# Kernel optimization log

Measured on AMD Instinct MI355X. Metric: run time of the kernel, lower is better.

## Reference

```python
"""Hybrid streaming encoder trunk (HGRN2 / GLA interleaved, macaron SwiGLU, DeepNorm post-LN, memory cross-attention): one inference step serving two request groups with the same weights.

Per layer i (DEPTH layers; token mixer = HGRN2 for even i, GLA for odd i):
  x <- LN(ALPHA*x + 0.5*SwiGLU_a(x))
  [mixer heads | memory-query heads] = split(x @ W_in_i)   (one combined input projection)
  x <- LN(ALPHA*x + concat(mixer_out, memory_attention_out) @ W_out_i)   (one output projection)
  x <- LN(ALPHA*x + 0.5*SwiGLU_b(x))
Both mixers are per-token causal gated linear recurrences S_t = diag(a_t) S_{t-1} + k_t v_t^T, o_t = S_t^T q_t,
evaluated in blocks of CHUNK frames with exact intra-block causal masking.

Inputs:
  x_prompt    (BATCH, SEQ, D_MODEL)          first frames of BATCH new streams (positions 0..SEQ-1)
  x_sample    (DEC_BATCH, DEC_SEQ, D_MODEL)  next frames of DEC_BATCH running streams (positions PAST_LEN..)
  mem_prompt  (BATCH, MEM_TOKENS, D_MODEL)   memory tokens of the prompt group
  cache_mem_k (DEPTH, DEC_BATCH, MEM_TOKENS, MEM_HEADS, MEM_HEAD_DIM)  cached memory keys (sample group)
  cache_mem_v (DEPTH, DEC_BATCH, MEM_TOKENS, MEM_HEADS, MEM_HEAD_DIM)  cached memory values
  state_hgrn  (N_HGRN_LAYERS, DEC_BATCH, HGRN_HEADS, HGRN_HEAD_DIM, HGRN_HEAD_DIM)  HGRN2 states
  state_gla   (N_GLA_LAYERS, DEC_BATCH, GLA_HEADS, GLA_KEY_DIM, GLA_VAL_DIM)       GLA states
  then the weights.
Returns the tuple
  (y_prompt (BATCH, SEQ, D_MODEL),
   y_sample (DEC_BATCH, DEC_SEQ, D_MODEL),
   state_hgrn_prompt (N_HGRN_LAYERS, BATCH, HGRN_HEADS, HGRN_HEAD_DIM, HGRN_HEAD_DIM),
   state_gla_prompt  (N_GLA_LAYERS, BATCH, GLA_HEADS, GLA_KEY_DIM, GLA_VAL_DIM),
   mem_k_prompt (DEPTH, BATCH, MEM_TOKENS, MEM_HEADS, MEM_HEAD_DIM),
   mem_v_prompt (DEPTH, BATCH, MEM_TOKENS, MEM_HEADS, MEM_HEAD_DIM),
   state_hgrn_sample (N_HGRN_LAYERS, DEC_BATCH, HGRN_HEADS, HGRN_HEAD_DIM, HGRN_HEAD_DIM),
   state_gla_sample  (N_GLA_LAYERS, DEC_BATCH, GLA_HEADS, GLA_KEY_DIM, GLA_VAL_DIM))
"""
import jax, jax.numpy as jnp
from jax import lax

D_MODEL = 1024
BATCH = 8
SEQ = 8192
DEPTH = 4
DEC_BATCH = 16
DEC_SEQ = 64

CHUNK = 64
N_MIXERS = 2
N_HGRN_LAYERS = (DEPTH + N_MIXERS - 1) // N_MIXERS
N_GLA_LAYERS = DEPTH // N_MIXERS
HGRN_HEAD_DIM = 128
HGRN_HEADS = D_MODEL // HGRN_HEAD_DIM
HGRN_WIDTH = HGRN_HEADS * HGRN_HEAD_DIM
GLA_HEADS = 4
GLA_KEY_DIM = D_MODEL // (2 * GLA_HEADS)
GLA_VAL_DIM = D_MODEL // GLA_HEADS
GLA_GATE_RANK = 16
GLA_TAU = 16.0
MEM_TOKENS = 256
MEM_HEADS = 4
MEM_HEAD_DIM = 128
MEM_WIDTH = MEM_HEADS * MEM_HEAD_DIM
D_FF = 2816
ALPHA = (2.0 * DEPTH) ** 0.25
BETA = (8.0 * DEPTH) ** -0.25
LN_EPS = 1e-5
RMS_EPS = 1e-6
GATE_CLAMP = 1.0 - 1e-6
HGRN_SPLITS = (HGRN_WIDTH, 2 * HGRN_WIDTH, 3 * HGRN_WIDTH, 4 * HGRN_WIDTH)
HGRN_IN = 4 * HGRN_WIDTH + MEM_WIDTH
HGRN_MIX_WIDTH = HGRN_WIDTH + MEM_WIDTH
GLA_QK = GLA_HEADS * GLA_KEY_DIM
GLA_V = GLA_HEADS * GLA_VAL_DIM
GLA_SPLITS = (GLA_QK, 2 * GLA_QK, 2 * GLA_QK + GLA_V, 2 * GLA_QK + 2 * GLA_V, 2 * GLA_QK + 2 * GLA_V + GLA_GATE_RANK)
GLA_IN = 2 * GLA_QK + 2 * GLA_V + GLA_GATE_RANK + MEM_WIDTH
GLA_MIX_WIDTH = GLA_V + MEM_WIDTH


def layer_norm(x, gain, bias):
    xf = x.astype(jnp.float32)
    mu = jnp.mean(xf, axis=-1, keepdims=True)
    var = jnp.mean(jnp.square(xf - mu), axis=-1, keepdims=True)
    return ((xf - mu) * lax.rsqrt(var + LN_EPS) * gain + bias).astype(x.dtype)


def swiglu(x, w_gate, w_up, w_down):
    return (jax.nn.silu(x @ w_gate) * (x @ w_up)) @ w_down


def gated_linear_attention(q, k, v, log_a, s0):
    """Per-token causal recurrence S_t = diag(exp(log_a_t)) S_{t-1} + k_t v_t^T, o_t = S_t^T q_t.
    q, k, log_a: (B, L, H, K); v: (B, L, H, V); s0: (B, H, K, V). Evaluated block by block
    (blocks of CHUNK frames), exact intra-block causal masking with stable pairwise decays."""
    B, L, H, K = q.shape
    V = v.shape[-1]
    C = min(CHUNK, L)
    N = L // C
    f32 = jnp.float32

    def chunks(t):
        return t.astype(f32).reshape(B, N, C, H, t.shape[-1]).swapaxes(0, 1)

    causal = jnp.tril(jnp.ones((C, C), dtype=bool))[None, :, :, None, None]

    def step(s, blk):
        qc, kc, vc, gc = blk
        b = jnp.cumsum(gc, axis=1)
        diff = b[:, :, None] - b[:, None]
        decay = jnp.where(causal, jnp.exp(jnp.minimum(diff, 0.0)), 0.0)
        scores = jnp.einsum('bthk,btshk,bshk->bhts', qc, decay, kc)
        o = (jnp.einsum('bhts,bshv->bthv', scores, vc)
             + jnp.einsum('bthk,bhkv->bthv', qc * jnp.exp(b), s))
        b_last = b[:, -1]
        s = (jnp.exp(b_last)[..., None] * s
             + jnp.einsum('bshk,bshv->bhkv', kc * jnp.exp(b_last[:, None] - b), vc))
        return s, o

    s_final, o = lax.scan(step, s0.astype(f32), (chunks(q), chunks(k), chunks(v), chunks(log_a)))
    return o.swapaxes(0, 1).reshape(B, L, H, V), s_final.astype(s0.dtype)


def head_rmsnorm_gate(o, gain, gate, dtype):
    B, L, H, V = o.shape
    o = o * lax.rsqrt(jnp.mean(o * o, axis=-1, keepdims=True) + RMS_EPS)
    return (o.reshape(B, L, H * V) * gain * jax.nn.silu(gate.astype(jnp.float32))).astype(dtype)


def hgrn2_mixer(x, w_in, lower_bound, norm_gain, s0):
    B, L, _ = x.shape
    q, f, i, g, xq = jnp.split(x @ w_in, HGRN_SPLITS, axis=-1)
    heads = lambda t: t.reshape(B, L, HGRN_HEADS, HGRN_HEAD_DIM)
    f32 = f.astype(jnp.float32)
    k = (1.0 - lower_bound) * jax.nn.sigmoid(-f32)
    log_f = jnp.log1p(-jnp.minimum(k, GATE_CLAMP))
    q = jax.nn.silu(q) * HGRN_HEAD_DIM ** -0.5
    o, s = gated_linear_attention(heads(q), heads(k), heads(i), heads(log_f), s0)
    return head_rmsnorm_gate(o, norm_gain, g, x.dtype), xq, s


def gla_mixer(x, w_in, w_gate2, b_gate, norm_gain, s0):
    B, L, _ = x.shape
    q, k, v, r, ga, xq = jnp.split(x @ w_in, GLA_SPLITS, axis=-1)
    heads_k = lambda t: t.reshape(B, L, GLA_HEADS, GLA_KEY_DIM)
    log_a = jax.nn.log_sigmoid((ga @ w_gate2 + b_gate).astype(jnp.float32)) / GLA_TAU
    o, s = gated_linear_attention(heads_k(q) * GLA_KEY_DIM ** -0.5, heads_k(k),
                                  v.reshape(B, L, GLA_HEADS, GLA_VAL_DIM), heads_k(log_a), s0)
    return head_rmsnorm_gate(o, norm_gain, r, x.dtype), xq, s


def memory_attention(xq, mem_k, mem_v):
    B, L, _ = xq.shape
    q = xq.reshape(B, L, MEM_HEADS, MEM_HEAD_DIM)
    s = jnp.einsum('blhd,bmhd->bhlm', q, mem_k).astype(jnp.float32) * MEM_HEAD_DIM ** -0.5
    p = jax.nn.softmax(s, axis=-1).astype(mem_v.dtype)
    return jnp.einsum('bhlm,bmhd->blhd', p, mem_v).reshape(B, L, MEM_WIDTH)


def run_trunk(x, mem_k, mem_v, s_hgrn, s_gla, ffn_w_gate, ffn_w_up, ffn_w_down, ln_gain, ln_bias,
              hgrn_w_in, hgrn_lb_logits, hgrn_norm, hgrn_w_out,
              gla_w_in, gla_w_gate2, gla_b_gate, gla_norm, gla_w_out):
    sm = jax.nn.softmax(hgrn_lb_logits.astype(jnp.float32), axis=0)
    lower_bounds = jnp.cumsum(sm, axis=0) - sm[0]
    new_h, new_g = [], []
    for layer in range(DEPTH):
        x = layer_norm(ALPHA * x + 0.5 * swiglu(x, ffn_w_gate[layer, 0], ffn_w_up[layer, 0], ffn_w_down[layer, 0]),
                       ln_gain[layer, 0], ln_bias[layer, 0])
        j = layer // N_MIXERS
        if layer % N_MIXERS == 0:
            mix, xq, s = hgrn2_mixer(x, hgrn_w_in[j], lower_bounds[j], hgrn_norm[j], s_hgrn[j])
            w_out = hgrn_w_out[j]
            new_h.append(s)
        else:
            mix, xq, s = gla_mixer(x, gla_w_in[j], gla_w_gate2[j], gla_b_gate[j], gla_norm[j], s_gla[j])
            w_out = gla_w_out[j]
            new_g.append(s)
        xo = memory_attention(xq, mem_k[layer], mem_v[layer])
        x = layer_norm(ALPHA * x + jnp.concatenate([mix, xo], axis=-1) @ w_out,
                       ln_gain[layer, 1], ln_bias[layer, 1])
        x = layer_norm(ALPHA * x + 0.5 * swiglu(x, ffn_w_gate[layer, 1], ffn_w_up[layer, 1], ffn_w_down[layer, 1]),
                       ln_gain[layer, 2], ln_bias[layer, 2])
    return x, jnp.stack(new_h), jnp.stack(new_g)


def setup_inputs(seed: int = 0) -> dict:
    key = jax.random.key(seed)
    ks = jax.random.split(key, 26)
    nrm = lambda k, shape, scale: jax.random.normal(k, shape, jnp.float32) * scale
    d = D_MODEL
    hgrn_col_scale = jnp.concatenate([jnp.ones((2 * HGRN_WIDTH,)), BETA * jnp.ones((HGRN_WIDTH,)),
                                      jnp.ones((HGRN_WIDTH + MEM_WIDTH,))])
    gla_col_scale = jnp.concatenate([jnp.ones((2 * GLA_QK,)), BETA * jnp.ones((GLA_V,)),
                                     jnp.ones((GLA_V + GLA_GATE_RANK + MEM_WIDTH,))])
    return {
        'x_prompt': nrm(ks[0], (BATCH, SEQ, d), 1.0),
        'x_sample': nrm(ks[1], (DEC_BATCH, DEC_SEQ, d), 1.0),
        'mem_prompt': nrm(ks[2], (BATCH, MEM_TOKENS, d), 1.0),
        'cache_mem_k': nrm(ks[3], (DEPTH, DEC_BATCH, MEM_TOKENS, MEM_HEADS, MEM_HEAD_DIM), 1.0),
        'cache_mem_v': nrm(ks[4], (DEPTH, DEC_BATCH, MEM_TOKENS, MEM_HEADS, MEM_HEAD_DIM), BETA),
        'state_hgrn': nrm(ks[5], (N_HGRN_LAYERS, DEC_BATCH, HGRN_HEADS, HGRN_HEAD_DIM, HGRN_HEAD_DIM), 0.5),
        'state_gla': nrm(ks[6], (N_GLA_LAYERS, DEC_BATCH, GLA_HEADS, GLA_KEY_DIM, GLA_VAL_DIM), 1.0),
        'ffn_w_gate': nrm(ks[7], (DEPTH, 2, d, D_FF), d ** -0.5),
        'ffn_w_up': nrm(ks[8], (DEPTH, 2, d, D_FF), d ** -0.5),
        'ffn_w_down': nrm(ks[9], (DEPTH, 2, D_FF, d), BETA * D_FF ** -0.5),
        'ln_gain': 1.0 + nrm(ks[10], (DEPTH, 3, d), 0.02),
        'ln_bias': nrm(ks[11], (DEPTH, 3, d), 0.02),
        'hgrn_w_in': nrm(ks[12], (N_HGRN_LAYERS, d, HGRN_IN), d ** -0.5) * hgrn_col_scale,
        'hgrn_lb_logits': nrm(ks[13], (N_HGRN_LAYERS, HGRN_WIDTH), 0.5),
        'hgrn_norm': 1.0 + nrm(ks[14], (N_HGRN_LAYERS, HGRN_WIDTH), 0.02),
        'hgrn_w_out': nrm(ks[15], (N_HGRN_LAYERS, HGRN_MIX_WIDTH, d), BETA * HGRN_MIX_WIDTH ** -0.5),
        'gla_w_in': nrm(ks[16], (N_GLA_LAYERS, d, GLA_IN), d ** -0.5) * gla_col_scale,
        'gla_w_gate2': nrm(ks[17], (N_GLA_LAYERS, GLA_GATE_RANK, GLA_QK), GLA_GATE_RANK ** -0.5),
        'gla_b_gate': nrm(ks[18], (N_GLA_LAYERS, GLA_QK), 0.1),
        'gla_norm': 1.0 + nrm(ks[19], (N_GLA_LAYERS, GLA_V), 0.02),
        'gla_w_out': nrm(ks[20], (N_GLA_LAYERS, GLA_MIX_WIDTH, d), BETA * GLA_MIX_WIDTH ** -0.5),
        'mem_w_k': nrm(ks[21], (DEPTH, d, MEM_WIDTH), d ** -0.5),
        'mem_w_v': nrm(ks[22], (DEPTH, d, MEM_WIDTH), BETA * d ** -0.5),
    }


def reference(x_prompt, x_sample, mem_prompt, cache_mem_k, cache_mem_v, state_hgrn, state_gla,
              ffn_w_gate, ffn_w_up, ffn_w_down, ln_gain, ln_bias,
              hgrn_w_in, hgrn_lb_logits, hgrn_norm, hgrn_w_out,
              gla_w_in, gla_w_gate2, gla_b_gate, gla_norm, gla_w_out, mem_w_k, mem_w_v):
    weights = (ffn_w_gate, ffn_w_up, ffn_w_down, ln_gain, ln_bias,
               hgrn_w_in, hgrn_lb_logits, hgrn_norm, hgrn_w_out,
               gla_w_in, gla_w_gate2, gla_b_gate, gla_norm, gla_w_out)
    b = x_prompt.shape[0]
    mem_k_prompt = jnp.einsum('bmd,ldc->lbmc', mem_prompt, mem_w_k).reshape(DEPTH, b, MEM_TOKENS, MEM_HEADS, MEM_HEAD_DIM)
    mem_v_prompt = jnp.einsum('bmd,ldc->lbmc', mem_prompt, mem_w_v).reshape(DEPTH, b, MEM_TOKENS, MEM_HEADS, MEM_HEAD_DIM)
    zeros_h = jnp.zeros((N_HGRN_LAYERS, b, HGRN_HEADS, HGRN_HEAD_DIM, HGRN_HEAD_DIM), x_prompt.dtype)
    zeros_g = jnp.zeros((N_GLA_LAYERS, b, GLA_HEADS, GLA_KEY_DIM, GLA_VAL_DIM), x_prompt.dtype)
    y_prompt, state_hgrn_prompt, state_gla_prompt = run_trunk(
        x_prompt, mem_k_prompt, mem_v_prompt, zeros_h, zeros_g, *weights)
    y_sample, state_hgrn_sample, state_gla_sample = run_trunk(
        x_sample, cache_mem_k, cache_mem_v, state_hgrn, state_gla, *weights)
    return (y_prompt, y_sample, state_hgrn_prompt, state_gla_prompt, mem_k_prompt, mem_v_prompt,
            state_hgrn_sample, state_gla_sample)
```

## Files before the change

### kernel.hip

```cpp
#include <hip/hip_runtime.h>
#include <hip/hip_cooperative_groups.h>
#include <cstdio>
namespace cg = cooperative_groups;

#ifndef ONE_LAUNCH
#define ONE_LAUNCH 1
#endif

#define LAS __attribute__((address_space(3)))
typedef unsigned short bf16_t;
typedef short bf16x8 __attribute__((ext_vector_type(8)));
typedef float f32x4 __attribute__((ext_vector_type(4)));
typedef float f32x2 __attribute__((ext_vector_type(2)));
typedef unsigned u32x4 __attribute__((ext_vector_type(4)));
typedef unsigned u32x2 __attribute__((ext_vector_type(2)));
typedef __bf16 nbf2 __attribute__((ext_vector_type(2)));

constexpr int D = 1024, MP = 65536, MS = 1024, MROWS = MP + MS, FF = 2816;
constexpr int HG_LD = 4608, GL_LD = 4096;
constexpr float ALPHA = 1.6817928305074292f;
constexpr int NTHR = 512;
constexpr int LDS_BYTES = 132 * 1024;

constexpr size_t O_Y = 0;
constexpr size_t O_SHP = (size_t)MROWS * D;
constexpr size_t O_SGP = O_SHP + 2u * 8 * 8 * 128 * 128;
constexpr size_t O_MK = O_SGP + 2u * 8 * 4 * 128 * 256;
constexpr size_t O_MV = O_MK + 4u * 2048 * 512;
constexpr size_t O_SHS = O_MV + 4u * 2048 * 512;
constexpr size_t O_SGS = O_SHS + 2u * 16 * 8 * 128 * 128;

constexpr size_t WS_WGU = 0;
constexpr size_t WS_WD = WS_WGU + 8ull * 5632 * 1024 * 2;
constexpr size_t WS_HWIN = WS_WD + 8ull * 1024 * 2816 * 2;
constexpr size_t WS_GWIN = WS_HWIN + 2ull * 4608 * 1024 * 2;
constexpr size_t WS_WOUT = WS_GWIN + 2ull * 4096 * 1024 * 2;
constexpr size_t WS_MEMW = WS_WOUT + 4ull * 1024 * 1536 * 2;
constexpr size_t WS_MEMP = WS_MEMW + 4096ull * 1024 * 2;
constexpr size_t WS_MKB = WS_MEMP + 2048ull * 1024 * 2;
constexpr size_t WS_MVB = WS_MKB + 4ull * 2048 * 512 * 2;
constexpr size_t WS_CKB = WS_MVB + 4ull * 2048 * 512 * 2;
constexpr size_t WS_CVB = WS_CKB + 4ull * 4096 * 512 * 2;
constexpr size_t WS_XN = WS_CVB + 4ull * 4096 * 512 * 2;
constexpr size_t WS_PROJ = WS_XN + (size_t)MROWS * 1024 * 2;
constexpr size_t WS_VEC = WS_PROJ + (size_t)MROWS * 4608 * 2;
constexpr size_t WS_BAR = WS_VEC + 3ull * (MROWS / 64) * 1024 * 4;
constexpr size_t WS_END = WS_BAR + 16384;

struct Params {
    const float* in[23];
    float* out;
    unsigned char* ws;
    int ph_lo, ph_hi;
};

__device__ __forceinline__ unsigned pk2(float lo, float hi) { f32x2 v = {lo, hi}; nbf2 b = __builtin_convertvector(v, nbf2); return __builtin_bit_cast(unsigned, b); }
__device__ __forceinline__ float bflo(unsigned u) { return __uint_as_float(u << 16); }
__device__ __forceinline__ float bfhi(unsigned u) { return __uint_as_float(u & 0xffff0000u); }
__device__ __forceinline__ bf16_t f2bf(float f) { unsigned u = pk2(f, 0.f); return (bf16_t)(u & 0xffffu); }
__device__ __forceinline__ float sigmoidf_(float x) { return 1.0f / (1.0f + __expf(-x)); }
__device__ __forceinline__ int ltid() { int t = threadIdx.x; asm volatile("" : "+v"(t)); return t; }
__device__ __forceinline__ int lbid() { int t = blockIdx.x; asm volatile("" : "+s"(t)); return t; }
#define MFMA16(a, b, c) __builtin_amdgcn_mfma_f32_16x16x32_bf16((a), (b), (c), 0, 0, 0)

constexpr int BM = 256, BK = 64, HALF = 128, HTB = HALF * BK * 2, NXCD = 8, WGM = 8;
__device__ __forceinline__ int lds_byte(int r, int c) { const int st = (r >> 4) * 2 + (c >> 5), rr = r & 15, cc = c & 31, ob = rr * 64 + cc * 2; return st * 1024 + (ob ^ (((ob >> 9) & 1) << 5)); }
__device__ __forceinline__ void stage_rc(int b, int& R, int& C) { const int st = b / 1024, sb = b % 1024, swz = sb ^ (((sb >> 9) & 1) << 5); R = (st >> 1) * 16 + swz / 64; C = (st & 1) * 32 + (swz % 64) / 2; }
__device__ __forceinline__ int perm32(int rho) { const int n = rho >> 4, i = rho & 15; return 8 * (i >> 2) + 4 * n + (i & 3); }

struct Unit { int pm, pn; };
struct StaticOrder {
    int nM, nN, nwg, G, c;
    __device__ __forceinline__ void init(int M, int N, int G_, int c_) { nM = M / BM; nN = N / BM; nwg = nM * nN; G = G_; c = c_; }
    __device__ __forceinline__ bool next(int i, Unit& u) const {
        const long L = (long)i * G + c; if (L >= nwg) return false;
        int wgid = (int)L; { const int q = nwg / NXCD, r = nwg % NXCD, xcd = wgid % NXCD, off = wgid / NXCD; wgid = (xcd < r ? xcd * (q + 1) : r * (q + 1) + (xcd - r) * q) + off; }
        const int nig = WGM * nN, gid = wgid / nig, fm = gid * WGM, gsz = (nM - fm) < WGM ? (nM - fm) : WGM;
        u.pm = fm + ((wgid % nig) % gsz); u.pn = (wgid % nig) / gsz; return true;
    }
};

enum { EPI_SWIGLU = 0, EPI_BF16 = 1, EPI_RES = 2, EPI_MEMKV = 3 };
struct Epi { int mode; bf16_t* ob; int ldo; float* xf; float scale; float* mk_out; float* mv_out; bf16_t* mkb; bf16_t* mvb; };

template <int MODE> __device__ __forceinline__ void gemm_epilogue(const f32x4 (&acc)[2][2][4][2], const Unit& u, int wr, int wc, int fr, int fq, const Epi& E) {
    const int row0 = u.pm * BM + wr * 64 + fr;
    if constexpr (MODE == EPI_SWIGLU) {
        const int col0 = u.pn * 128 + wc * 32 + 8 * fq;
#pragma unroll
        for (int ai = 0; ai < 2; ++ai)
#pragma unroll
            for (int m = 0; m < 4; ++m) {
                bf16_t* rowp = E.ob + (size_t)(row0 + ai * HALF + m * 16) * E.ldo + col0;
                float h[8];
#pragma unroll
                for (int n = 0; n < 2; ++n)
#pragma unroll
                    for (int j = 0; j < 4; ++j) { const float g = acc[ai][0][m][n][j], up = acc[ai][1][m][n][j]; h[n * 4 + j] = g * up * __builtin_amdgcn_rcpf(1.0f + __expf(-g)); }
                u32x4 w; w.x = pk2(h[0], h[1]); w.y = pk2(h[2], h[3]); w.z = pk2(h[4], h[5]); w.w = pk2(h[6], h[7]);
                *(u32x4*)rowp = w;
            }
    } else if constexpr (MODE == EPI_BF16) {
        const int col0 = u.pn * BM + wc * 32 + 8 * fq;
#pragma unroll
        for (int ai = 0; ai < 2; ++ai)
#pragma unroll
            for (int m = 0; m < 4; ++m) {
                bf16_t* rowp = E.ob + (size_t)(row0 + ai * HALF + m * 16) * E.ldo + col0;
#pragma unroll
                for (int bj = 0; bj < 2; ++bj) {
                    const f32x4 v0 = acc[ai][bj][m][0], v1 = acc[ai][bj][m][1];
                    u32x4 w; w.x = pk2(v0[0], v0[1]); w.y = pk2(v0[2], v0[3]); w.z = pk2(v1[0], v1[1]); w.w = pk2(v1[2], v1[3]);
                    *(u32x4*)(rowp + bj * HALF) = w;
                }
            }
    } else if constexpr (MODE == EPI_RES) {
        const int col0 = u.pn * BM + wc * 32 + 4 * fq;
#pragma unroll
        for (int ai = 0; ai < 2; ++ai)
#pragma unroll
            for (int m = 0; m < 4; ++m) {
                float* rowp = E.xf + (size_t)(row0 + ai * HALF + m * 16) * D + col0;
#pragma unroll
                for (int bj = 0; bj < 2; ++bj)
#pragma unroll
                    for (int n = 0; n < 2; ++n) { f32x4 x = *(const f32x4*)(rowp + bj * HALF + n * 16); x = x * ALPHA + acc[ai][bj][m][n] * E.scale; *(f32x4*)(rowp + bj * HALF + n * 16) = x; }
                asm volatile("" ::: "memory");
            }
    } else {
        const int colt = u.pn * BM; const int l = colt >> 10, kv = (colt >> 9) & 1, cc0 = (colt & 511) + wc * 32 + 4 * fq;
        float* of = (kv ? E.mv_out : E.mk_out) + (size_t)l * 2048 * 512;
        bf16_t* ob = (kv ? E.mvb : E.mkb) + (size_t)l * 2048 * 512;
#pragma unroll
        for (int ai = 0; ai < 2; ++ai)
#pragma unroll
            for (int m = 0; m < 4; ++m) {
                const size_t ro = (size_t)(row0 + ai * HALF + m * 16) * 512 + cc0;
#pragma unroll
                for (int bj = 0; bj < 2; ++bj)
#pragma unroll
                    for (int n = 0; n < 2; ++n) { const f32x4 v = acc[ai][bj][m][n]; *(f32x4*)(of + ro + bj * HALF + n * 16) = v; u32x2 w; w.x = pk2(v[0], v[1]); w.y = pk2(v[2], v[3]); *(u32x2*)(ob + ro + bj * HALF + n * 16) = w; }
            }
    }
}

template <int MODE> __device__ __forceinline__ void gemm_phase(LAS unsigned char* lds, const bf16_t* Ag, int lda, const bf16_t* Btg, int M, int N, int K, const Epi& E) {
    int tid_ = threadIdx.x; asm volatile("" : "+v"(tid_));
    const int tid = tid_, wid = __builtin_amdgcn_readfirstlane(tid >> 6), lane = tid & 63, wr = wid >> 2, wc = wid & 3, fr = lane & 15, fq = lane >> 4;
    const int nt = K / BK;
    constexpr bool PERM = (MODE == EPI_SWIGLU || MODE == EPI_BF16);
    StaticOrder S; S.init(M, N, (int)gridDim.x, lbid());
    unsigned voffA[2], voffB[2];
#pragma unroll
    for (int i = 0; i < 2; ++i) { int R, C; stage_rc(tid * 16 + i * 8192, R, C); const int Rb = PERM ? ((R & ~31) + perm32(R & 31)) : R;
        voffA[i] = (unsigned)(R * lda + C) * 2u; voffB[i] = (unsigned)(Rb * K + C) * 2u; }
    const size_t kstep = (size_t)(BK * 2);
    const size_t hstepA = (size_t)HALF * lda * 2, hstepB = (size_t)HALF * K * 2;
    const size_t tstepA = 2 * hstepA, tstepB = 2 * hstepB;
    const unsigned ldsw = (unsigned)wid * 1024u;
    const int aoff = lds_byte(wr * 64 + fr, fq * 8), boff = lds_byte(wc * 32 + fr, fq * 8);
#define PG8_SA(b, h) (((b) * 2 + (h)) * HTB)
#define PG8_SB(b, h) ((4 + (b) * 2 + (h)) * HTB)
#define PG8_STAGE(bufoff, gbase, voff) do { _Pragma("unroll") for (int _i = 0; _i < 2; ++_i) \
        __builtin_amdgcn_global_load_lds((const unsigned*)((const char*)(gbase) + (voff)[_i]), (LAS unsigned*)(lds + (bufoff) + ldsw + _i * 8192), 16, 0, 0); } while (0)
#define PG8_LDA(dst, b, h) do { _Pragma("unroll") for (int m = 0; m < 4; ++m) _Pragma("unroll") for (int k = 0; k < 2; ++k) dst[m][k] = *(const LAS bf16x8*)(lds + PG8_SA(b, h) + aoff + m * 2048 + k * 1024); } while (0)
#define PG8_LDB(dst, b, h) do { _Pragma("unroll") for (int n = 0; n < 2; ++n) _Pragma("unroll") for (int k = 0; k < 2; ++k) dst[n][k] = *(const LAS bf16x8*)(lds + PG8_SB(b, h) + boff + n * 2048 + k * 1024); } while (0)
#define PG8_MMA(ai, bj, At, Bt) do { __builtin_amdgcn_s_setprio(1); _Pragma("unroll") for (int m = 0; m < 4; ++m) _Pragma("unroll") for (int n = 0; n < 2; ++n) _Pragma("unroll") for (int k = 0; k < 2; ++k) \
        acc[ai][bj][m][n] = __builtin_amdgcn_mfma_f32_16x16x32_bf16(Bt[n][k], At[m][k], acc[ai][bj][m][n], 0, 0, 0); __builtin_amdgcn_s_setprio(0); } while (0)
#define PG8_WAIT_V(n) asm volatile("s_waitcnt vmcnt(" #n ")" ::: "memory")
#define PG8_WAIT_L(n) asm volatile("s_waitcnt lgkmcnt(" #n ")" ::: "memory")
#define PG8_BAR __builtin_amdgcn_s_barrier()
#define PG8_SCHED __builtin_amdgcn_sched_barrier(0)
    Unit cur, nxt; int ui = 0;
    if (!S.next(0, cur)) return;
    f32x4 acc[2][2][4][2];
#pragma unroll
    for (int a = 0; a < 2; ++a)
#pragma unroll
        for (int b = 0; b < 2; ++b)
#pragma unroll
            for (int m = 0; m < 4; ++m)
#pragma unroll
                for (int n = 0; n < 2; ++n) acc[a][b][m][n] = (f32x4){0.f, 0.f, 0.f, 0.f};
    bf16x8 At[4][2], B0[2][2], B1[2][2];
    const char* cA = (const char*)Ag + (size_t)cur.pm * tstepA; const char* cB = (const char*)Btg + (size_t)cur.pn * tstepB;
    PG8_STAGE(PG8_SB(0, 0), cB, voffB); PG8_STAGE(PG8_SA(0, 0), cA, voffA); PG8_STAGE(PG8_SB(0, 1), cB + hstepB, voffB); PG8_STAGE(PG8_SA(0, 1), cA + hstepA, voffA);
    if (wr == 1) PG8_BAR;
    PG8_WAIT_V(4); PG8_BAR;
    PG8_STAGE(PG8_SB(1, 0), cB + kstep, voffB); PG8_STAGE(PG8_SA(1, 0), cA + kstep, voffA); PG8_STAGE(PG8_SB(1, 1), cB + hstepB + kstep, voffB);
    PG8_WAIT_V(6); PG8_BAR;
    for (;;) {
        const bool has_next = S.next(ui + 1, nxt);
        const char* nA = has_next ? (const char*)Ag + (size_t)nxt.pm * tstepA : cA; const char* nB = has_next ? (const char*)Btg + (size_t)nxt.pn * tstepB : cB;
        for (int t = 0; t < nt; t += 2) {
            const bool last = (t == nt - 2);
            const char* a1 = cA + (size_t)(t + 1) * kstep;
            const char* a2 = last ? nA : cA + (size_t)(t + 2) * kstep; const char* b2 = last ? nB : cB + (size_t)(t + 2) * kstep;
            const char* a3 = a2 + kstep; const char* b3 = b2 + kstep;
            PG8_LDB(B0, 0, 0); PG8_SCHED; PG8_LDA(At, 0, 0); PG8_STAGE(PG8_SA(1, 1), a1 + hstepA, voffA);
            PG8_WAIT_L(8); PG8_BAR; PG8_WAIT_L(0); PG8_MMA(0, 0, At, B0); PG8_BAR; PG8_SCHED;
            PG8_LDB(B1, 0, 1); PG8_STAGE(PG8_SB(0, 0), b2, voffB);
            PG8_BAR; PG8_WAIT_L(0); PG8_MMA(0, 1, At, B1); PG8_BAR;
            PG8_LDA(At, 0, 1); PG8_STAGE(PG8_SA(0, 0), a2, voffA);
            PG8_BAR; PG8_WAIT_L(0); PG8_MMA(1, 0, At, B0); PG8_BAR; PG8_SCHED;
            PG8_STAGE(PG8_SB(0, 1), b2 + hstepB, voffB);
            PG8_WAIT_V(6); PG8_BAR; PG8_MMA(1, 1, At, B1); PG8_BAR;
            PG8_LDB(B0, 1, 0); PG8_SCHED; PG8_LDA(At, 1, 0); PG8_STAGE(PG8_SA(0, 1), a2 + hstepA, voffA);
            PG8_WAIT_L(8); PG8_BAR; PG8_WAIT_L(0); PG8_MMA(0, 0, At, B0); PG8_BAR; PG8_SCHED;
            PG8_LDB(B1, 1, 1); PG8_STAGE(PG8_SB(1, 0), b3, voffB);
            PG8_BAR; PG8_WAIT_L(0); PG8_MMA(0, 1, At, B1); PG8_BAR;
            PG8_LDA(At, 1, 1); PG8_STAGE(PG8_SA(1, 0), a3, voffA);
            PG8_BAR; PG8_WAIT_L(0); PG8_MMA(1, 0, At, B0); PG8_BAR; PG8_SCHED;
            PG8_STAGE(PG8_SB(1, 1), b3 + hstepB, voffB);
            PG8_WAIT_V(6); PG8_BAR; PG8_MMA(1, 1, At, B1); PG8_BAR;
        }
        gemm_epilogue<MODE>(acc, cur, wr, wc, fr, fq, E);
        if (!has_next) break;
#pragma unroll
        for (int a = 0; a < 2; ++a)
#pragma unroll
            for (int b = 0; b < 2; ++b)
#pragma unroll
                for (int m = 0; m < 4; ++m)
#pragma unroll
                    for (int n = 0; n < 2; ++n) acc[a][b][m][n] = (f32x4){0.f, 0.f, 0.f, 0.f};
        cur = nxt; cA = nA; cB = nB; ++ui;
    }
    PG8_WAIT_V(0);
    if (wr == 0) PG8_BAR;
    PG8_BAR;
#undef PG8_SA
#undef PG8_SB
#undef PG8_STAGE
#undef PG8_LDA
#undef PG8_LDB
#undef PG8_MMA
#undef PG8_WAIT_V
#undef PG8_WAIT_L
#undef PG8_BAR
#undef PG8_SCHED
}

__device__ __forceinline__ void transpose_job(LAS unsigned char* lds, const float* src, int ld, int K, int c0, int ncols, bf16_t* dst, int rowmode, int drow0) {
    LAS float* tile = (LAS float*)lds;
    int tid_ = threadIdx.x; asm volatile("" : "+v"(tid_)); const int tid = tid_;
    const int nkt = K / 64, nct = ncols / 64, ntiles = nkt * nct;
    for (int t = lbid(); t < ntiles; t += gridDim.x) {
        const int kt = t % nkt, ct = t / nkt;
        const int k0 = kt * 64, n0 = ct * 64;
        { const int kr = tid >> 4, c4 = (tid & 15) * 4;
#pragma unroll
          for (int rr = 0; rr < 64; rr += 32) { const f32x4 v = *(const f32x4*)(src + (size_t)(k0 + kr + rr) * ld + c0 + n0 + c4);
              tile[(kr + rr) * 65 + c4 + 0] = v[0]; tile[(kr + rr) * 65 + c4 + 1] = v[1]; tile[(kr + rr) * 65 + c4 + 2] = v[2]; tile[(kr + rr) * 65 + c4 + 3] = v[3]; } }
        __syncthreads();
        { const int n = tid >> 3, k8 = (tid & 7) * 8; float v[8];
#pragma unroll
          for (int i = 0; i < 8; ++i) v[i] = tile[(k8 + i) * 65 + n];
          const int c = c0 + n0 + n; int drow;
          if (rowmode == 0) drow = drow0 + c; else drow = 256 * (c >> 7) + (c & 127) + (rowmode == 2 ? 128 : 0);
          u32x4 w; w.x = pk2(v[0], v[1]); w.y = pk2(v[2], v[3]); w.z = pk2(v[4], v[5]); w.w = pk2(v[6], v[7]);
          *(u32x4*)(dst + (size_t)drow * K + k0 + k8) = w; }
        __syncthreads();
    }
}
__device__ __forceinline__ void convert_job(const float* src, bf16_t* dst, float* dstf, size_t n) {
    const size_t nv = n / 8;
    for (size_t i = (size_t)lbid() * NTHR + ltid(); i < nv; i += (size_t)gridDim.x * NTHR) {
        const f32x4 a = *(const f32x4*)(src + i * 8), b = *(const f32x4*)(src + i * 8 + 4);
        u32x4 w; w.x = pk2(a[0], a[1]); w.y = pk2(a[2], a[3]); w.z = pk2(b[0], b[1]); w.w = pk2(b[2], b[3]);
        *(u32x4*)(dst + i * 8) = w;
        if (dstf) { *(f32x4*)(dstf + i * 8) = a; *(f32x4*)(dstf + i * 8 + 4) = b; }
    }
}
__device__ __forceinline__ void prep_phase(LAS unsigned char* lds, const Params& p) {
    unsigned char* ws = p.ws;
    for (int jb = 0; jb < 52; ++jb) {
        const float* src; int ld, K, c0, ncols, rowmode, drow0; bf16_t* dst;
        if (jb < 24) { const int lf = jb / 3, t = jb % 3;
            if (t < 2) { src = (t == 0 ? p.in[7] : p.in[8]) + (size_t)lf * 1024 * FF; ld = FF; K = 1024; c0 = 0; ncols = FF; dst = (bf16_t*)(ws + WS_WGU) + (size_t)lf * 5632 * 1024; rowmode = 1 + t; drow0 = 0; }
            else { src = p.in[9] + (size_t)lf * FF * 1024; ld = 1024; K = FF; c0 = 0; ncols = 1024; dst = (bf16_t*)(ws + WS_WD) + (size_t)lf * 1024 * FF; rowmode = 0; drow0 = 0; }
        } else if (jb < 44) { const int j = (jb - 24) / 10, t = (jb - 24) % 10; rowmode = 0; K = 1024;
            if (t < 4) {
                src = p.in[12] + (size_t)j * 1024 * 4608; ld = 4608; dst = (bf16_t*)(ws + WS_HWIN) + (size_t)j * 4608 * 1024;
                c0 = t == 0 ? 0 : (t == 1 ? 3072 : (t == 2 ? 2048 : 4096)); ncols = t == 0 ? 2048 : (t == 3 ? 512 : 1024); drow0 = (t == 0 ? 0 : (t == 1 ? 2048 : (t == 2 ? 3072 : 4096))) - c0;
            } else if (t < 8) {
                src = p.in[16] + (size_t)j * 1024 * 3600; ld = 3600; dst = (bf16_t*)(ws + WS_GWIN) + (size_t)j * 4096 * 1024; const int u = t - 4;
                c0 = u == 0 ? 0 : (u == 1 ? 2048 : (u == 2 ? 1024 : 3088)); ncols = u == 3 ? 512 : 1024; drow0 = (u == 0 ? 0 : (u == 1 ? 1536 : (u == 2 ? 2560 : 3584))) - c0;
            } else { src = (t == 8 ? p.in[15] : p.in[20]) + (size_t)j * 1536 * 1024; ld = 1024; K = 1536; c0 = 0; ncols = 1024; dst = (bf16_t*)(ws + WS_WOUT) + (size_t)(2 * j + (t - 8)) * 1024 * 1536; drow0 = 0; }
        } else { const int l = (jb - 44) >> 1, kv = (jb - 44) & 1; src = (kv ? p.in[22] : p.in[21]) + (size_t)l * 1024 * 512; ld = 512; K = 1024; c0 = 0; ncols = 512; dst = (bf16_t*)(ws + WS_MEMW); rowmode = 0; drow0 = l * 1024 + kv * 512; }
        transpose_job(lds, src, ld, K, c0, ncols, dst, rowmode, drow0);
    }
    for (int j = 0; j < 2; ++j) {
        const float* gs = p.in[16] + (size_t)j * 1024 * 3600; bf16_t* gd = (bf16_t*)(ws + WS_GWIN) + (size_t)j * 4096 * 1024;
        const float* w2 = p.in[17] + (size_t)j * 16 * 512;
        for (int i = lbid() * NTHR + ltid(); i < 512 * 1024; i += gridDim.x * NTHR) {
            const int c = i >> 10, kk = i & 1023; float sacc = 0.f;
#pragma unroll
            for (int r = 0; r < 16; ++r) sacc += gs[(size_t)kk * 3600 + 3072 + r] * w2[r * 512 + c];
            gd[(size_t)(1024 + c) * 1024 + kk] = f2bf(sacc);
        }
    }
    for (int jb = 0; jb < 5; ++jb) {
        const float* src; bf16_t* dst; float* dstf = nullptr; size_t n;
        if (jb == 0) { src = p.in[0]; dst = (bf16_t*)(ws + WS_XN); dstf = p.out + O_Y; n = (size_t)MP * D; }
        else if (jb == 1) { src = p.in[1]; dst = (bf16_t*)(ws + WS_XN) + (size_t)MP * D; dstf = p.out + O_Y + (size_t)MP * D; n = (size_t)MS * D; }
        else if (jb == 2) { src = p.in[2]; dst = (bf16_t*)(ws + WS_MEMP); n = (size_t)2048 * 1024; }
        else if (jb == 3) { src = p.in[3]; dst = (bf16_t*)(ws + WS_CKB); n = (size_t)4 * 4096 * 512; }
        else { src = p.in[4]; dst = (bf16_t*)(ws + WS_CVB); n = (size_t)4 * 4096 * 512; }
        convert_job(src, dst, dstf, n);
    }
}

__device__ __forceinline__ void ln_phase(float* x, bf16_t* xn, const float* gain, const float* bias) {
    int tid_ = threadIdx.x; asm volatile("" : "+v"(tid_));
    const int lane = tid_ & 63, wv = tid_ >> 6;
    f32x4 g[4], b[4];
#pragma unroll
    for (int i = 0; i < 4; ++i) { g[i] = *(const f32x4*)(gain + 4 * lane + 256 * i); b[i] = *(const f32x4*)(bias + 4 * lane + 256 * i); }
    for (int row = lbid() * 8 + wv; row < MROWS; row += gridDim.x * 8) {
        float* xr = x + (size_t)row * D; f32x4 v[4]; float s = 0.f;
#pragma unroll
        for (int i = 0; i < 4; ++i) { v[i] = *(const f32x4*)(xr + 4 * lane + 256 * i); s += (v[i][0] + v[i][1]) + (v[i][2] + v[i][3]); }
#pragma unroll
        for (int o = 32; o >= 1; o >>= 1) s += __shfl_xor(s, o);
        const float mu = s * (1.0f / 1024.0f); float q = 0.f;
#pragma unroll
        for (int i = 0; i < 4; ++i) { const f32x4 d = v[i] - mu; q += (d[0] * d[0] + d[1] * d[1]) + (d[2] * d[2] + d[3] * d[3]); }
#pragma unroll
        for (int o = 32; o >= 1; o >>= 1) q += __shfl_xor(q, o);
        const float rs = 1.0f / sqrtf(q * (1.0f / 1024.0f) + 1e-5f);
#pragma unroll
        for (int i = 0; i < 4; ++i) { const f32x4 o = (v[i] - mu) * rs * g[i] + b[i]; *(f32x4*)(xr + 4 * lane + 256 * i) = o;
            u32x2 w; w.x = pk2(o[0], o[1]); w.y = pk2(o[2], o[3]); *(u32x2*)(xn + (size_t)row * D + 4 * lane + 256 * i) = w; }
    }
}

__device__ __forceinline__ void headnorm_phase(bf16_t* proj, int ld, int ocol, int gcol, int lanes_per_head  , const float* gain) {
    int tid_ = threadIdx.x; asm volatile("" : "+v"(tid_));
    const int lane = tid_ & 63, wv = tid_ >> 6;
    float gn[2][8];
#pragma unroll
    for (int hh = 0; hh < 2; ++hh)
#pragma unroll
        for (int i = 0; i < 8; ++i) gn[hh][i] = gain[hh * 512 + 8 * lane + i];
    const float invn = lanes_per_head == 16 ? (1.0f / 128.0f) : (1.0f / 256.0f);
    for (int row = lbid() * 8 + wv; row < MROWS; row += gridDim.x * 8) {
        bf16_t* pr = proj + (size_t)row * ld;
#pragma unroll
        for (int hh = 0; hh < 2; ++hh) {
            const u32x4 ov = *(const u32x4*)(pr + ocol + hh * 512 + 8 * lane), gv = *(const u32x4*)(pr + gcol + hh * 512 + 8 * lane);
            float o[8], g[8];
#pragma unroll
            for (int i = 0; i < 4; ++i) { o[2 * i] = bflo(ov[i]); o[2 * i + 1] = bfhi(ov[i]); g[2 * i] = bflo(gv[i]); g[2 * i + 1] = bfhi(gv[i]); }
            float s = 0.f;
#pragma unroll
            for (int i = 0; i < 8; ++i) s += o[i] * o[i];
            s += __shfl_xor(s, 1); s += __shfl_xor(s, 2); s += __shfl_xor(s, 4); s += __shfl_xor(s, 8);
            if (lanes_per_head == 32) s += __shfl_xor(s, 16);
            const float rs = 1.0f / sqrtf(s * invn + 1e-6f);
            float r[8];
#pragma unroll
            for (int i = 0; i < 8; ++i) r[i] = o[i] * rs * gn[hh][i] * g[i] * sigmoidf_(g[i]);
            u32x4 w; w.x = pk2(r[0], r[1]); w.y = pk2(r[2], r[3]); w.z = pk2(r[4], r[5]); w.w = pk2(r[6], r[7]);
            *(u32x4*)(pr + ocol + hh * 512 + 8 * lane) = w;
        }
    }
}

constexpr int MP_G = 0, MP_T = 32768, MP_KTT = 34816, MP_END = MP_KTT + 128 * 72 * 2;
static_assert(MP_END <= 131072, "prepass LDS");

struct PrepArgs {
    bf16_t* proj; int ld; size_t row0; int qcol, kcol, gcol; int gla;
    const float* lb0; const float* lb1; int lbj; const float* bgate;
    bf16_t* ktb;
    float* em; float* el; float* elm;
};

__device__ __forceinline__ void mixprep_item(LAS unsigned char* lds, const PrepArgs& a) {
    int tid_ = threadIdx.x; asm volatile("" : "+v"(tid_));
    const int tid = tid_;
    LAS float* G = (LAS float*)(lds + MP_G); LAS float* T = (LAS float*)(lds + MP_T); LAS bf16_t* KTT = (LAS bf16_t*)(lds + MP_KTT);
    const int t0 = tid >> 4, cv = tid & 15, c8 = cv * 8;
    float cA[8], cB[8];
#pragma unroll
    for (int i = 0; i < 8; ++i) {
        if (a.gla) { cA[i] = a.bgate[c8 + i]; cB[i] = 0.f; }
        else { float lb = 0.f; if (a.lbj == 1) lb = sigmoidf_(a.lb1[c8 + i] - a.lb0[c8 + i]); cA[i] = lb; cB[i] = 1.0f - lb; }
    }
    const float qscale = 0.08838834764831845f;
    bf16_t* base = a.proj + a.row0 * a.ld;
    float qv[2][8], kv[2][8];
#pragma unroll
    for (int rr = 0; rr < 2; ++rr) {
        const bf16_t* rp = base + (size_t)(t0 + 32 * rr) * a.ld + c8;
        const u32x4 rq = *(const u32x4*)(rp + a.qcol), rk = *(const u32x4*)(rp + a.kcol);
        u32x4 rg = {0u, 0u, 0u, 0u}; if (a.gla) rg = *(const u32x4*)(rp + a.gcol);
        float gvv[8];
#pragma unroll
        for (int i = 0; i < 8; ++i) {
            const unsigned uq = rq[i >> 1], uk = rk[i >> 1], ug = rg[i >> 1];
            const float q = (i & 1) ? bfhi(uq) : bflo(uq), k = (i & 1) ? bfhi(uk) : bflo(uk);
            if (a.gla) {
                const float g = ((i & 1) ? bfhi(ug) : bflo(ug)) + cA[i];
                qv[rr][i] = q * qscale; kv[rr][i] = k;
                gvv[i] = (fminf(g, 0.f) - __logf(1.0f + __expf(-fabsf(g)))) * (1.0f / 16.0f);
            } else {
                qv[rr][i] = q * sigmoidf_(q) * qscale;
                const float e = __expf(-k), r = 1.0f / (1.0f + e);
                kv[rr][i] = cB[i] * e * r;
                gvv[i] = __logf(fmaxf(cA[i] + cB[i] * r, 1e-6f));
            }
        }
        LAS float* gp = G + (t0 + 32 * rr) * 128 + c8;
        *(LAS f32x4*)gp = (f32x4){gvv[0], gvv[1], gvv[2], gvv[3]}; *(LAS f32x4*)(gp + 4) = (f32x4){gvv[4], gvv[5], gvv[6], gvv[7]};
    }
    __syncthreads();
    { const int k = tid & 127, sg = tid >> 7; float run = 0.f;
#pragma unroll
      for (int i = 0; i < 16; ++i) { run += G[(16 * sg + i) * 128 + k]; G[(16 * sg + i) * 128 + k] = run; }
      T[sg * 128 + k] = run; }
    __syncthreads();
    {
        float tA[8], tB[8], tC[8], bmid[8], blast[8];
        { const f32x4 x0 = *(const LAS f32x4*)(T + c8), x1 = *(const LAS f32x4*)(T + c8 + 4), y0 = *(const LAS f32x4*)(T + 128 + c8), y1 = *(const LAS f32x4*)(T + 128 + c8 + 4),
              z0 = *(const LAS f32x4*)(T + 256 + c8), z1 = *(const LAS f32x4*)(T + 256 + c8 + 4);
          const f32x4 m0 = *(const LAS f32x4*)(G + 31 * 128 + c8), m1 = *(const LAS f32x4*)(G + 31 * 128 + c8 + 4), l0 = *(const LAS f32x4*)(G + 63 * 128 + c8), l1 = *(const LAS f32x4*)(G + 63 * 128 + c8 + 4);
#pragma unroll
          for (int i = 0; i < 4; ++i) { tA[i] = x0[i]; tA[4 + i] = x1[i]; tB[i] = x0[i] + y0[i]; tB[4 + i] = x1[i] + y1[i]; tC[i] = tB[i] + z0[i]; tC[4 + i] = tB[4 + i] + z1[i];
              bmid[i] = m0[i] + tA[i]; bmid[4 + i] = m1[i] + tA[4 + i]; blast[i] = l0[i] + tC[i]; blast[4 + i] = l1[i] + tC[4 + i]; } }
#pragma unroll
        for (int rr = 0; rr < 2; ++rr) {
            const int t = t0 + 32 * rr, sg = t >> 4;
            const f32x4 g0 = *(const LAS f32x4*)(G + t * 128 + c8), g1 = *(const LAS f32x4*)(G + t * 128 + c8 + 4);
            float qt[8], kt[8];
#pragma unroll
            for (int i = 0; i < 8; ++i) {
                const float off = sg == 0 ? 0.f : (sg == 1 ? tA[i] : (sg == 2 ? tB[i] : tC[i]));
                const float b = (i < 4 ? g0[i & 3] : g1[i & 3]) + off;
                qt[i] = qv[rr][i] * __expf(fminf(b - bmid[i], 80.f));
                kt[i] = kv[rr][i] * __expf(fminf(bmid[i] - b, 80.f));
            }
            bf16_t* rp = base + (size_t)t * a.ld + c8;
            u32x4 w;
            w.x = pk2(qt[0], qt[1]); w.y = pk2(qt[2], qt[3]); w.z = pk2(qt[4], qt[5]); w.w = pk2(qt[6], qt[7]); *(u32x4*)(rp + a.qcol) = w;
            w.x = pk2(kt[0], kt[1]); w.y = pk2(kt[2], kt[3]); w.z = pk2(kt[4], kt[5]); w.w = pk2(kt[6], kt[7]); *(u32x4*)(rp + a.kcol) = w;
#pragma unroll
            for (int i = 0; i < 4; ++i) { KTT[(c8 + 2 * i) * 72 + t] = (bf16_t)(w[i] & 0xffffu); KTT[(c8 + 2 * i + 1) * 72 + t] = (bf16_t)(w[i] >> 16); }
        }
        if (t0 == 0) {
            f32x4 v0, v1;
#pragma unroll
            for (int i = 0; i < 4; ++i) { v0[i] = __expf(bmid[i]); v1[i] = __expf(bmid[4 + i]); }
            *(f32x4*)(a.em + c8) = v0; *(f32x4*)(a.em + c8 + 4) = v1;
#pragma unroll
            for (int i = 0; i < 4; ++i) { v0[i] = __expf(blast[i]); v1[i] = __expf(blast[4 + i]); }
            *(f32x4*)(a.el + c8) = v0; *(f32x4*)(a.el + c8 + 4) = v1;
#pragma unroll
            for (int i = 0; i < 4; ++i) { v0[i] = __expf(blast[i] - bmid[i]); v1[i] = __expf(blast[4 + i] - bmid[4 + i]); }
            *(f32x4*)(a.elm + c8) = v0; *(f32x4*)(a.elm + c8 + 4) = v1;
        }
    }
    __syncthreads();
    { const int k = tid >> 2, j = tid & 3;
      const u32x4 w0 = *(const LAS u32x4*)(KTT + k * 72 + 16 * j), w1 = *(const LAS u32x4*)(KTT + k * 72 + 16 * j + 8);
      *(u32x4*)(a.ktb + k * 64 + 16 * j) = w0; *(u32x4*)(a.ktb + k * 64 + 16 * j + 8) = w1; }
    __syncthreads();
}

constexpr int MX_QT = 0, MX_KT = MX_QT + 17408, MX_KTT = MX_KT + 17408, MX_VT = MX_KTT + 18432, MX_PP = MX_VT + 4608, MX_ST = MX_PP + 9216, MX_END = MX_ST + 8704;
static_assert(MX_END <= 131072, "mixer LDS");

struct ChainArgs {
    bf16_t* proj; int ld; size_t row0; int nchunks;
    int qcol, kcol, vcol;
    const bf16_t* ktb;
    size_t ktb_stride;
    const float* em; const float* el; const float* elm; int vec_stride;
    const float* s0; float* sout; int sstride;
};

__device__ __forceinline__ void mixer_chain(LAS unsigned char* lds, const ChainArgs& a) {
    int tid_ = threadIdx.x; asm volatile("" : "+v"(tid_));
    const int tid = tid_, wid = __builtin_amdgcn_readfirstlane(tid >> 6), lane = tid & 63, fr = lane & 15, fq = lane >> 4;
    LAS bf16_t* QT = (LAS bf16_t*)(lds + MX_QT); LAS bf16_t* KT = (LAS bf16_t*)(lds + MX_KT); LAS bf16_t* KTT = (LAS bf16_t*)(lds + MX_KTT);
    LAS bf16_t* VT = (LAS bf16_t*)(lds + MX_VT); LAS bf16_t* PP = (LAS bf16_t*)(lds + MX_PP); LAS bf16_t* ST = (LAS bf16_t*)(lds + MX_ST);
    const int t0 = tid >> 4, c8 = (tid & 15) * 8;
    f32x4 Sacc[2];
#pragma unroll
    for (int vi = 0; vi < 2; ++vi)
#pragma unroll
        for (int j = 0; j < 4; ++j) Sacc[vi][j] = a.s0 ? a.s0[(size_t)(16 * wid + 4 * fq + j) * a.sstride + 16 * vi + fr] : 0.f;
    u32x4 rq[2], rk[2], rkt[2], rv; f32x4 vem, vel, velm;
    rv = (u32x4){0u, 0u, 0u, 0u};
    auto issue_loads = [&](int c) {
        const bf16_t* base = a.proj + (a.row0 + (size_t)c * 64) * a.ld;
#pragma unroll
        for (int rr = 0; rr < 2; ++rr) { const bf16_t* rp = base + (size_t)(t0 + 32 * rr) * a.ld + c8; rq[rr] = *(const u32x4*)(rp + a.qcol); rk[rr] = *(const u32x4*)(rp + a.kcol); }
        const bf16_t* kp = a.ktb + (size_t)c * a.ktb_stride + (tid >> 2) * 64 + 16 * (tid & 3);
        rkt[0] = *(const u32x4*)kp; rkt[1] = *(const u32x4*)(kp + 8);
        if (tid < 256) rv = *(const u32x4*)(base + (size_t)(tid >> 2) * a.ld + a.vcol + 8 * (tid & 3));
        const size_t vo = (size_t)c * a.vec_stride + 16 * wid + 4 * fq;
        vem = *(const f32x4*)(a.em + vo); vel = *(const f32x4*)(a.el + vo); velm = *(const f32x4*)(a.elm + vo);
    };
    issue_loads(0);
    for (int c = 0; c < a.nchunks; ++c) {
#pragma unroll
        for (int rr = 0; rr < 2; ++rr) { *(LAS u32x4*)(QT + (t0 + 32 * rr) * 136 + c8) = rq[rr]; *(LAS u32x4*)(KT + (t0 + 32 * rr) * 136 + c8) = rk[rr]; }
        { LAS bf16_t* kp = KTT + (tid >> 2) * 72 + 16 * (tid & 3); *(LAS u32x4*)kp = rkt[0]; *(LAS u32x4*)(kp + 8) = rkt[1]; }
        if (tid < 256) { const int tv = tid >> 2, v8 = (tid & 3) * 8;
#pragma unroll
            for (int i = 0; i < 8; ++i) VT[(v8 + i) * 72 + tv] = (bf16_t)((i & 1) ? (rv[i >> 1] >> 16) : (rv[i >> 1] & 0xffffu)); }
#pragma unroll
        for (int vi = 0; vi < 2; ++vi) { u32x2 w; w.x = pk2(Sacc[vi][0] * vem[0], Sacc[vi][1] * vem[1]); w.y = pk2(Sacc[vi][2] * vem[2], Sacc[vi][3] * vem[3]); *(LAS u32x2*)(ST + (16 * vi + fr) * 136 + 16 * wid + 4 * fq) = w; }
        const f32x4 cel = vel, celm = velm;
        if (c + 1 < a.nchunks) issue_loads(c + 1);
        __syncthreads();
        { const int ti = wid >> 1;
#pragma unroll
          for (int sh = 0; sh < 2; ++sh) { const int si = 2 * (wid & 1) + sh; f32x4 pa = {0.f, 0.f, 0.f, 0.f};
              if (si <= ti) {
#pragma unroll
                  for (int kk = 0; kk < 4; ++kk) { const bf16x8 A = *(const LAS bf16x8*)(KT + (16 * si + fr) * 136 + 32 * kk + 8 * fq), B = *(const LAS bf16x8*)(QT + (16 * ti + fr) * 136 + 32 * kk + 8 * fq); pa = MFMA16(A, B, pa); }
                  if (si == ti) {
#pragma unroll
                      for (int j = 0; j < 4; ++j) if (4 * fq + j > fr) pa[j] = 0.f; }
              }
              u32x2 w; w.x = pk2(pa[0], pa[1]); w.y = pk2(pa[2], pa[3]); *(LAS u32x2*)(PP + (16 * ti + fr) * 72 + 16 * si + 4 * fq) = w; } }
        __syncthreads();
        { const int ti = wid >> 1, vi = wid & 1; f32x4 o = {0.f, 0.f, 0.f, 0.f};
#pragma unroll
          for (int kk = 0; kk < 2; ++kk) { const bf16x8 A = *(const LAS bf16x8*)(VT + (16 * vi + fr) * 72 + 32 * kk + 8 * fq), B = *(const LAS bf16x8*)(PP + (16 * ti + fr) * 72 + 32 * kk + 8 * fq); o = MFMA16(A, B, o); }
#pragma unroll
          for (int kk = 0; kk < 4; ++kk) { const bf16x8 A = *(const LAS bf16x8*)(ST + (16 * vi + fr) * 136 + 32 * kk + 8 * fq), B = *(const LAS bf16x8*)(QT + (16 * ti + fr) * 136 + 32 * kk + 8 * fq); o = MFMA16(A, B, o); }
          u32x2 w; w.x = pk2(o[0], o[1]); w.y = pk2(o[2], o[3]);
          *(u32x2*)(a.proj + (a.row0 + (size_t)c * 64 + 16 * ti + fr) * a.ld + a.vcol + 16 * vi + 4 * fq) = w; }
#pragma unroll
        for (int vi = 0; vi < 2; ++vi) { f32x4 u = {0.f, 0.f, 0.f, 0.f};
#pragma unroll
            for (int kk = 0; kk < 2; ++kk) { const bf16x8 A = *(const LAS bf16x8*)(KTT + (16 * wid + fr) * 72 + 32 * kk + 8 * fq), B = *(const LAS bf16x8*)(VT + (16 * vi + fr) * 72 + 32 * kk + 8 * fq); u = MFMA16(A, B, u); }
            Sacc[vi] = Sacc[vi] * cel + u * celm; }
        __syncthreads();
    }
#pragma unroll
    for (int vi = 0; vi < 2; ++vi)
#pragma unroll
        for (int j = 0; j < 4; ++j) a.sout[(size_t)(16 * wid + 4 * fq + j) * a.sstride + 16 * vi + fr] = Sacc[vi][j];
}

constexpr int AT_PITCH = 264;
__device__ __forceinline__ void mem_attn(LAS unsigned char* lds, const bf16_t* Kb, const bf16_t* Vb, bf16_t* Q, int ld, int nrows) {
    int tid_ = threadIdx.x; asm volatile("" : "+v"(tid_));
    const int tid = tid_, wid = __builtin_amdgcn_readfirstlane(tid >> 6), lane = tid & 63, fr = lane & 15, fq = lane >> 4;
    LAS bf16_t* VT = (LAS bf16_t*)lds;
#pragma unroll
    for (int it = 0; it < 8; ++it) { const int idx = tid + NTHR * it, key = idx >> 4, v8 = (idx & 15) * 8; const u32x4 v = *(const u32x4*)(Vb + (size_t)key * 512 + v8);
#pragma unroll
        for (int i = 0; i < 8; ++i) VT[(v8 + i) * AT_PITCH + key] = (bf16_t)((i & 1) ? (v[i >> 1] >> 16) : (v[i >> 1] & 0xffffu)); }
    __syncthreads();
    const float sc = 0.08838834764831845f;
    for (int q0 = wid * 16; q0 < nrows; q0 += 128) {
        bf16x8 Qf0, Qf1, Qf2, Qf3;
        { const bf16_t* qp = Q + (size_t)(q0 + fr) * ld + 8 * fq; Qf0 = *(const bf16x8*)(qp); Qf1 = *(const bf16x8*)(qp + 32); Qf2 = *(const bf16x8*)(qp + 64); Qf3 = *(const bf16x8*)(qp + 96); }
        f32x4 s[16];
#pragma unroll
        for (int a = 0; a < 16; ++a) {
            const bf16_t* kp = Kb + (size_t)(16 * a + fr) * 512 + 8 * fq;
            f32x4 t = {0.f, 0.f, 0.f, 0.f};
            t = MFMA16(*(const bf16x8*)(kp), Qf0, t); t = MFMA16(*(const bf16x8*)(kp + 32), Qf1, t); t = MFMA16(*(const bf16x8*)(kp + 64), Qf2, t); t = MFMA16(*(const bf16x8*)(kp + 96), Qf3, t);
            s[a] = t;
            if ((a & 1) == 1) asm volatile("" ::: "memory");
        }
        float mx = -3.0e38f;
#pragma unroll
        for (int a = 0; a < 16; ++a) mx = fmaxf(fmaxf(mx, fmaxf(s[a][0], s[a][1])), fmaxf(s[a][2], s[a][3]));
        mx = fmaxf(mx, __shfl_xor(mx, 16)); mx = fmaxf(mx, __shfl_xor(mx, 32));
        float sum = 0.f; u32x2 pk[16];
#pragma unroll
        for (int a = 0; a < 16; ++a) { const float e0 = __expf((s[a][0] - mx) * sc), e1 = __expf((s[a][1] - mx) * sc), e2 = __expf((s[a][2] - mx) * sc), e3 = __expf((s[a][3] - mx) * sc);
            sum += (e0 + e1) + (e2 + e3); pk[a].x = pk2(e0, e1); pk[a].y = pk2(e2, e3); }
        sum += __shfl_xor(sum, 16); sum += __shfl_xor(sum, 32);
        const float inv = 1.0f / sum;
        f32x4 o[8];
#pragma unroll
        for (int dt = 0; dt < 8; ++dt) o[dt] = (f32x4){0.f, 0.f, 0.f, 0.f};
#pragma unroll
        for (int ap = 0; ap < 8; ++ap) {
            const u32x4 bv = {pk[2 * ap].x, pk[2 * ap].y, pk[2 * ap + 1].x, pk[2 * ap + 1].y};
            const bf16x8 B = __builtin_bit_cast(bf16x8, bv);
#pragma unroll
            for (int dt = 0; dt < 8; ++dt) {
                const u32x2 lo = *(const LAS u32x2*)(VT + (16 * dt + fr) * AT_PITCH + 32 * ap + 4 * fq), hi = *(const LAS u32x2*)(VT + (16 * dt + fr) * AT_PITCH + 32 * ap + 16 + 4 * fq);
                const u32x4 av = {lo.x, lo.y, hi.x, hi.y};
                o[dt] = MFMA16(__builtin_bit_cast(bf16x8, av), B, o[dt]);
            }
        }
#pragma unroll
        for (int dt = 0; dt < 8; ++dt) { u32x2 w; w.x = pk2(o[dt][0] * inv, o[dt][1] * inv); w.y = pk2(o[dt][2] * inv, o[dt][3] * inv);
            *(u32x2*)(Q + (size_t)(q0 + fr) * ld + 16 * dt + 4 * fq) = w; }
    }
    __syncthreads();
}

constexpr int NCHUNK = MROWS / 64;
__device__ __forceinline__ void mixprep_phase(LAS unsigned char* lds, const Params& p, int layer) {
    const int j = layer >> 1, gla = layer & 1, w = lbid(), G = gridDim.x;
    bf16_t* proj = (bf16_t*)(p.ws + WS_PROJ);
    const int ld = gla ? GL_LD : HG_LD, nh = gla ? 4 : 8;
    bf16_t* ktb = (bf16_t*)(p.ws + WS_XN);
    float* vec = (float*)(p.ws + WS_VEC);
    const int xq = gla ? 3584 : 4096;
    for (int it = w; it < 256 + 64; it += G) {
        const bf16_t* Kb; const bf16_t* Vb; bf16_t* Qp; int nrows;
        if (it < 256) { const int bh = it >> 3, grp = it & 7, b = bh >> 2, h = bh & 3;
            Kb = (const bf16_t*)(p.ws + WS_MKB) + ((size_t)layer * 2048 + b * 256) * 512 + h * 128;
            Vb = (const bf16_t*)(p.ws + WS_MVB) + ((size_t)layer * 2048 + b * 256) * 512 + h * 128;
            Qp = proj + ((size_t)b * 8192 + grp * 1024) * ld + xq + h * 128; nrows = 1024;
        } else { const int bh = it - 256, b = bh >> 2, h = bh & 3;
            Kb = (const bf16_t*)(p.ws + WS_CKB) + ((size_t)layer * 4096 + b * 256) * 512 + h * 128;
            Vb = (const bf16_t*)(p.ws + WS_CVB) + ((size_t)layer * 4096 + b * 256) * 512 + h * 128;
            Qp = proj + ((size_t)MP + b * 64) * ld + xq + h * 128; nrows = 64;
        }
        mem_attn(lds, Kb, Vb, Qp, ld, nrows);
    }
    for (int it = w; it < NCHUNK * nh; it += G) {
        const int ci = it / nh, h = it % nh;
        PrepArgs a;
        a.proj = proj; a.ld = ld; a.row0 = (size_t)ci * 64; a.gla = gla; a.lbj = j;
        if (gla) { a.qcol = h * 128; a.kcol = 512 + h * 128; a.gcol = 1024 + h * 128; a.bgate = p.in[18] + j * 512 + h * 128; a.lb0 = a.lb1 = nullptr; }
        else { a.qcol = h * 128; a.kcol = 1024 + h * 128; a.gcol = 0; a.bgate = nullptr; a.lb0 = p.in[13] + h * 128; a.lb1 = p.in[13] + 1024 + h * 128; }
        a.ktb = ktb + ((size_t)ci * nh + h) * 8192;
        a.em = vec + (size_t)ci * 1024 + h * 128; a.el = a.em + (size_t)NCHUNK * 1024; a.elm = a.el + (size_t)NCHUNK * 1024;
        mixprep_item(lds, a);
    }
}
__device__ __forceinline__ void chain_phase(LAS unsigned char* lds, const Params& p, int layer) {
    const int j = layer >> 1, gla = layer & 1, w = lbid(), G = gridDim.x;
    bf16_t* proj = (bf16_t*)(p.ws + WS_PROJ);
    const int ld = gla ? GL_LD : HG_LD;
    const int nvs = gla ? 8 : 4, nh = gla ? 4 : 8, vdim = gla ? 256 : 128;
    const bf16_t* ktb = (const bf16_t*)(p.ws + WS_XN);
    const float* vec = (const float*)(p.ws + WS_VEC);
    const int n_prompt = 8 * nh * nvs  , n_sample = 16 * nh * nvs  ;
    for (int it = w; it < n_prompt + n_sample; it += G) {
        const bool smp = it >= n_prompt; const int id = smp ? it - n_prompt : it;
        const int lo = id & 7, rest = id >> 3, vs = rest % nvs, hi = rest / nvs, bh = lo + 8 * hi, b = bh / nh, h = bh % nh;
        ChainArgs a;
        a.proj = proj; a.ld = ld;
        a.row0 = smp ? (size_t)MP + (size_t)b * 64 : (size_t)b * 8192; a.nchunks = smp ? 1 : 128;
        const int ci0 = smp ? 1024 + b : b * 128;
        if (gla) { a.qcol = h * 128; a.kcol = 512 + h * 128; a.vcol = 2560 + h * 256 + 32 * vs; }
        else { a.qcol = h * 128; a.kcol = 1024 + h * 128; a.vcol = 3072 + h * 128 + 32 * vs; }
        a.ktb = ktb + ((size_t)ci0 * nh + h) * 8192; a.ktb_stride = (size_t)nh * 8192;
        a.em = vec + (size_t)ci0 * 1024 + h * 128; a.el = a.em + (size_t)NCHUNK * 1024; a.elm = a.el + (size_t)NCHUNK * 1024; a.vec_stride = 1024;
        const size_t per_b = (size_t)nh * 128 * vdim, so = ((size_t)b * nh + h) * 128 * vdim + 32 * vs;
        if (smp) { a.s0 = (gla ? p.in[6] : p.in[5]) + (size_t)j * 16 * per_b + so; a.sout = p.out + (gla ? O_SGS : O_SHS) + (size_t)j * 16 * per_b + so; }
        else { a.s0 = nullptr; a.sout = p.out + (gla ? O_SGP : O_SHP) + (size_t)j * 8 * per_b + so; }
        a.sstride = vdim;
        mixer_chain(lds, a);
    }
}

#define XB_TMO      128
#define XB_XCNT(j)  (256  + 64 * (j))
#define XB_XSUB(j)  (1280 + 64 * (j))
#define XB_XGEN(j)  (2304 + 64 * (j))
#define XB_TOP      3328
#define XB_TOPGEN   3392
#define XCD_BAR_WORDS 3456
#define XB_SPIN_CAP (1u << 22)
__device__ __forceinline__ unsigned xb_ld(unsigned* p)              { return __hip_atomic_load(p, __ATOMIC_RELAXED, __HIP_MEMORY_SCOPE_AGENT); }
__device__ __forceinline__ unsigned xb_add(unsigned* p, unsigned v) { return __hip_atomic_fetch_add(p, v, __ATOMIC_RELAXED, __HIP_MEMORY_SCOPE_AGENT); }
__device__ __forceinline__ unsigned xb_xcc_id() { return (unsigned)__builtin_amdgcn_s_getreg((3 << 11) | 20) & 0xFu; }
#define XB_SPIN(cond, bar) do { unsigned _sp = 0; while (cond) { __builtin_amdgcn_s_sleep(1); \
    if ((++_sp & 255u) == 0u) { if (xb_ld(&(bar)[XB_TMO])) break; if (_sp > XB_SPIN_CAP) { atomicAdd(&(bar)[XB_TMO], 1u); break; } } } } while (0)
struct XcdBarrier { unsigned* bar; unsigned x; volatile LAS unsigned* st; };
__device__ __forceinline__ XcdBarrier xcd_barrier_post(unsigned* bar, volatile LAS unsigned* st) {
    XcdBarrier b; b.bar = bar; b.x = xb_xcc_id(); b.st = st;
    if (threadIdx.x == 0) (void)xb_add(&bar[XB_XCNT(b.x)], 1u);
    return b;
}
__device__ __forceinline__ void xcd_barrier_complete(unsigned* bar, unsigned x, unsigned& nloc, unsigned& nx) {
    const unsigned G = gridDim.x * gridDim.y * gridDim.z;
    unsigned sum, cnt, mine, sp = 0u;
    for (;;) {
        sum = 0u; cnt = 0u; mine = 0u;
#pragma unroll
        for (unsigned j = 0; j < 16; ++j) { const unsigned c = xb_ld(&bar[XB_XCNT(j)]); sum += c; cnt += (c > 0u) ? 1u : 0u; mine = (j == x) ? c : mine; }
        if (sum == G) break;
        __builtin_amdgcn_s_sleep(1);
        if ((++sp & 255u) == 0u) { if (xb_ld(&bar[XB_TMO])) break; if (sp > XB_SPIN_CAP) { atomicAdd(&bar[XB_TMO], 1u); break; } }
    }
    nloc = mine > 0u ? mine : 1u; nx = cnt > 0u ? cnt : 1u;
}
__device__ __forceinline__ void xcd_barrier(const XcdBarrier& b) {
    asm volatile("s_waitcnt vmcnt(0)" ::: "memory");
    __syncthreads();
    if (threadIdx.x == 0) {
        unsigned* bar = b.bar;
        __builtin_amdgcn_s_waitcnt(0);
        unsigned nloc = b.st[0], nx = b.st[1];
        if (nloc == 0u) { xcd_barrier_complete(bar, b.x, nloc, nx); b.st[0] = nloc; b.st[1] = nx; }
        const unsigned old = xb_add(&bar[XB_XSUB(b.x)], 1u);
        const unsigned gen = old / nloc;
        if (old + 1u == (gen + 1u) * nloc) {
            __builtin_amdgcn_fence(__ATOMIC_RELEASE, "agent");
            asm volatile("s_waitcnt vmcnt(0)" ::: "memory");
            const unsigned og = xb_add(&bar[XB_TOP], 1u);
            const unsigned tg = og / nx;
            if (og + 1u == (tg + 1u) * nx) xb_add(&bar[XB_TOPGEN], 1u);
            else XB_SPIN(xb_ld(&bar[XB_TOPGEN]) == tg, bar);
            __builtin_amdgcn_fence(__ATOMIC_ACQUIRE, "agent");
            xb_add(&bar[XB_XGEN(b.x)], 1u);
            asm volatile("s_waitcnt vmcnt(0)" ::: "memory");
        } else {
            XB_SPIN(xb_ld(&bar[XB_XGEN(b.x)]) == gen, bar);
            __builtin_amdgcn_fence(__ATOMIC_ACQUIRE, "agent");
            asm volatile("s_waitcnt vmcnt(0)" ::: "memory");
        }
    }
    __syncthreads();
}

constexpr int PPL = 12;
constexpr int NPHASE = 2 + 4 * PPL;
constexpr int LDS_ST_OFF = 131072;
__global__ void __launch_bounds__(NTHR, 2) trunk_fwd(Params p) {
    extern __shared__ __attribute__((aligned(16))) unsigned char lds_raw[];
    LAS unsigned char* lds = (LAS unsigned char*)lds_raw;
    if (p.ph_hi - p.ph_lo > 1) {
        if (threadIdx.x < 4) ((LAS unsigned*)(lds + LDS_ST_OFF))[threadIdx.x] = 0u;
        __syncthreads();
        (void)xcd_barrier_post((unsigned*)(p.ws + WS_BAR), (volatile LAS unsigned*)(lds + LDS_ST_OFF));
    }
    for (int ph = p.ph_lo; ph < p.ph_hi; ++ph) {
        if (ph == 0) prep_phase(lds, p);
        else if (ph == 1) { Epi E{EPI_MEMKV, nullptr, 0, nullptr, 0.f, p.out + O_MK, p.out + O_MV, (bf16_t*)(p.ws + WS_MKB), (bf16_t*)(p.ws + WS_MVB)};
            gemm_phase<EPI_MEMKV>(lds, (const bf16_t*)(p.ws + WS_MEMP), 1024, (const bf16_t*)(p.ws + WS_MEMW), 2048, 4096, 1024, E); }
        else {
            const int layer = (ph - 2) / PPL, s = (ph - 2) % PPL, gla = layer & 1, j = layer >> 1;
            if (s == 0 || s == 9) { const int lf = layer * 2 + (s == 9);
                Epi E{EPI_SWIGLU, ((bf16_t*)(p.ws + WS_PROJ)), FF, nullptr, 0.f, nullptr, nullptr, nullptr, nullptr};
                gemm_phase<EPI_SWIGLU>(lds, ((bf16_t*)(p.ws + WS_XN)), 1024, (const bf16_t*)(p.ws + WS_WGU) + (size_t)lf * 5632 * 1024, MROWS, 5632, 1024, E); }
            else if (s == 1 || s == 10) { const int lf = layer * 2 + (s == 10);
                Epi E{EPI_RES, nullptr, 0, (p.out + O_Y), 0.5f, nullptr, nullptr, nullptr, nullptr};
                gemm_phase<EPI_RES>(lds, ((bf16_t*)(p.ws + WS_PROJ)), FF, (const bf16_t*)(p.ws + WS_WD) + (size_t)lf * 1024 * FF, MROWS, 1024, FF, E); }
            else if (s == 2 || s == 8 || s == 11) { const int li = layer * 3 + (s == 2 ? 0 : (s == 8 ? 1 : 2));
                ln_phase((p.out + O_Y), ((bf16_t*)(p.ws + WS_XN)), p.in[10] + li * 1024, p.in[11] + li * 1024); }
            else if (s == 3) {
                Epi E{EPI_BF16, ((bf16_t*)(p.ws + WS_PROJ)), gla ? GL_LD : HG_LD, nullptr, 0.f, nullptr, nullptr, nullptr, nullptr};
                if (gla) gemm_phase<EPI_BF16>(lds, ((bf16_t*)(p.ws + WS_XN)), 1024, (const bf16_t*)(p.ws + WS_GWIN) + (size_t)j * 4096 * 1024, MROWS, 4096, 1024, E);
                else gemm_phase<EPI_BF16>(lds, ((bf16_t*)(p.ws + WS_XN)), 1024, (const bf16_t*)(p.ws + WS_HWIN) + (size_t)j * 4608 * 1024, MROWS, 4608, 1024, E); }
            else if (s == 4) mixprep_phase(lds, p, layer);
            else if (s == 5) chain_phase(lds, p, layer);
            else if (s == 6) { if (gla) headnorm_phase(((bf16_t*)(p.ws + WS_PROJ)), GL_LD, 2560, 1536, 32, p.in[19] + j * 1024); else headnorm_phase(((bf16_t*)(p.ws + WS_PROJ)), HG_LD, 3072, 2048, 16, p.in[14] + j * 1024); }
            else if (s == 7) {
                Epi E{EPI_RES, nullptr, 0, (p.out + O_Y), 1.0f, nullptr, nullptr, nullptr, nullptr};
                gemm_phase<EPI_RES>(lds, ((bf16_t*)(p.ws + WS_PROJ)) + (gla ? 2560 : 3072), gla ? GL_LD : HG_LD, (const bf16_t*)(p.ws + WS_WOUT) + (size_t)layer * 1024 * 1536, MROWS, 1024, 1536, E); }
        }
        if (ph + 1 < p.ph_hi) {
            if (ph == 0) cg::this_grid().sync();
            else { XcdBarrier bar; bar.bar = (unsigned*)(p.ws + WS_BAR); bar.x = xb_xcc_id(); bar.st = (volatile LAS unsigned*)(lds + LDS_ST_OFF); xcd_barrier(bar); }
        }
    }
}

extern "C" void kernel_launch(void* const* d_in, const int* in_sizes, int n_in, void* d_out, int out_size, void* d_ws, size_t ws_size, hipStream_t stream) {
    static int grid = 0;
    if (grid == 0) {
        if (n_in != 23 || ws_size < WS_END) { fprintf(stderr, "kernel_launch: need 23 inputs and %zu bytes of workspace; got %d, %zu\n", (size_t)WS_END, n_in, ws_size); grid = -1; return; }
        if (hipFuncSetAttribute((const void*)trunk_fwd, hipFuncAttributeMaxDynamicSharedMemorySize, LDS_BYTES) != hipSuccess) { fprintf(stderr, "kernel_launch: hipFuncSetAttribute failed\n"); grid = -1; return; }
        int dev = 0, cus = 0, per_cu = 0;
        (void)hipGetDevice(&dev); (void)hipDeviceGetAttribute(&cus, hipDeviceAttributeMultiprocessorCount, dev);
        (void)hipOccupancyMaxActiveBlocksPerMultiprocessor(&per_cu, (const void*)trunk_fwd, NTHR, LDS_BYTES);
        if (per_cu < 1) { fprintf(stderr, "kernel_launch: occupancy query says %d blocks per CU\n", per_cu); per_cu = 1; }
        (void)hipGetLastError();
        grid = cus;
    }
    if (grid < 0) return;
    Params p{};
    for (int i = 0; i < 23; ++i) p.in[i] = (const float*)d_in[i];
    p.out = (float*)d_out; p.ws = (unsigned char*)d_ws;
#if ONE_LAUNCH
    (void)hipMemsetAsync((unsigned char*)d_ws + WS_BAR, 0, 16384, stream);
    p.ph_lo = 0; p.ph_hi = NPHASE;
    void* args[] = {&p};
    hipError_t e = hipLaunchCooperativeKernel((const void*)trunk_fwd, dim3(grid), dim3(NTHR), args, LDS_BYTES, stream);
    if (e != hipSuccess) fprintf(stderr, "cooperative launch failed: %s (grid %d)\n", hipGetErrorString(e), grid);
#else
    for (int ph = 0; ph < NPHASE; ++ph) {
        p.ph_lo = ph; p.ph_hi = ph + 1;
        hipLaunchKernelGGL(trunk_fwd, dim3(grid), dim3(NTHR), LDS_BYTES, stream, p);
    }
#endif
}
```

Baseline: 17.90 ms.

## Fold LayerNorm into GEMM epilogues via row stats and gain-folded weights

Result: faster. 17.29 ms (-3.4%).

```diff
diff --git a/kernel.hip b/kernel.hip
--- a/kernel.hip
+++ b/kernel.hip
@@ -20,7 +20,8 @@
 constexpr int HG_LD = 4608, GL_LD = 4096;
 constexpr float ALPHA = 1.6817928305074292f;
 constexpr int NTHR = 512;
-constexpr int LDS_BYTES = 132 * 1024;
+constexpr int LDS_BYTES = 136 * 1024;
+constexpr int LDS_X = 131072;
 
 constexpr size_t O_Y = 0;
 constexpr size_t O_SHP = (size_t)MROWS * D;
@@ -45,7 +46,12 @@
 constexpr size_t WS_PROJ = WS_XN + (size_t)MROWS * 1024 * 2;
 constexpr size_t WS_VEC = WS_PROJ + (size_t)MROWS * 4608 * 2;
 constexpr size_t WS_BAR = WS_VEC + 3ull * (MROWS / 64) * 1024 * 4;
-constexpr size_t WS_END = WS_BAR + 16384;
+constexpr size_t WS_STATS = WS_BAR + 16384;
+constexpr size_t WS_CV_WGU = WS_STATS + 12ull * MROWS * 8;
+constexpr size_t WS_CV_HWIN = WS_CV_WGU + 8ull * 2 * 5632 * 4;
+constexpr size_t WS_CV_GWIN = WS_CV_HWIN + 2ull * 2 * 4608 * 4;
+constexpr size_t WS_ZERO_END = WS_CV_GWIN + 2ull * 2 * 4096 * 4;
+constexpr size_t WS_END = WS_ZERO_END;
 
 struct Params {
     const float* in[23];
@@ -81,52 +87,95 @@
 };
 
 enum { EPI_SWIGLU = 0, EPI_BF16 = 1, EPI_RES = 2, EPI_MEMKV = 3 };
-struct Epi { int mode; bf16_t* ob; int ldo; float* xf; float scale; float* mk_out; float* mv_out; bf16_t* mkb; bf16_t* mvb; };
-
-template <int MODE> __device__ __forceinline__ void gemm_epilogue(const f32x4 (&acc)[2][2][4][2], const Unit& u, int wr, int wc, int fr, int fq, const Epi& E) {
+struct Epi { int mode; bf16_t* ob; int ldo; float* xf; float scale; float* mk_out; float* mv_out; bf16_t* mkb; bf16_t* mvb;
+             const float* st_in; const float* v1; const float* v2; float* st_out; bf16_t* ybf; };
+__device__ __forceinline__ void row_mu_rstd(const LAS float* XS, bool has, int rl, float& mu, float& rstd) {
+    if (has) { const f32x2 q = *(const LAS f32x2*)(XS + 2 * rl); mu = q.x * (1.0f / 1024.0f); rstd = 1.0f / sqrtf(fmaxf(q.y * (1.0f / 1024.0f) - mu * mu, 0.f) + 1e-5f); }
+    else { mu = 0.f; rstd = 1.0f; }
+}
+
+template <int MODE> __device__ __forceinline__ void gemm_epilogue(const f32x4 (&acc)[2][2][4][2], const Unit& u, int wr, int wc, int fr, int fq, const Epi& E, LAS unsigned char* lds) {
     const int row0 = u.pm * BM + wr * 64 + fr;
+    const LAS float* XS = (const LAS float*)(lds + LDS_X); const bool has = (E.st_in != nullptr); const int rl0 = wr * 64 + fr;
     if constexpr (MODE == EPI_SWIGLU) {
         const int col0 = u.pn * 128 + wc * 32 + 8 * fq;
+        const int cl = wc * 32 + 8 * fq;
+        f32x4 c1g[2], c2g[2], c1u[2], c2u[2];
+#pragma unroll
+        for (int n = 0; n < 2; ++n) {
+            if (has) { c1g[n] = *(const LAS f32x4*)(XS + 512 + cl + 4 * n); c2g[n] = *(const LAS f32x4*)(XS + 768 + cl + 4 * n); c1u[n] = *(const LAS f32x4*)(XS + 512 + cl + 128 + 4 * n); c2u[n] = *(const LAS f32x4*)(XS + 768 + cl + 128 + 4 * n); }
+            else { c1g[n] = c2g[n] = c1u[n] = c2u[n] = (f32x4){0.f, 0.f, 0.f, 0.f}; }
+        }
 #pragma unroll
         for (int ai = 0; ai < 2; ++ai)
 #pragma unroll
             for (int m = 0; m < 4; ++m) {
-                bf16_t* rowp = E.ob + (size_t)(row0 + ai * HALF + m * 16) * E.ldo + col0;
+                const int row = row0 + ai * HALF + m * 16;
+                float mu, rstd; row_mu_rstd(XS, has, rl0 + ai * HALF + m * 16, mu, rstd);
+                bf16_t* rowp = E.ob + (size_t)row * E.ldo + col0;
                 float h[8];
 #pragma unroll
                 for (int n = 0; n < 2; ++n)
 #pragma unroll
-                    for (int j = 0; j < 4; ++j) { const float g = acc[ai][0][m][n][j], up = acc[ai][1][m][n][j]; h[n * 4 + j] = g * up * __builtin_amdgcn_rcpf(1.0f + __expf(-g)); }
+                    for (int j = 0; j < 4; ++j) { const float g = rstd * (acc[ai][0][m][n][j] - mu * c1g[n][j]) + c2g[n][j], up = rstd * (acc[ai][1][m][n][j] - mu * c1u[n][j]) + c2u[n][j];
+                        h[n * 4 + j] = g * up * __builtin_amdgcn_rcpf(1.0f + __expf(-g)); }
                 u32x4 w; w.x = pk2(h[0], h[1]); w.y = pk2(h[2], h[3]); w.z = pk2(h[4], h[5]); w.w = pk2(h[6], h[7]);
                 *(u32x4*)rowp = w;
             }
     } else if constexpr (MODE == EPI_BF16) {
-        const int col0 = u.pn * BM + wc * 32 + 8 * fq;
+        const int col0 = u.pn * BM + wc * 32 + 8 * fq, cl = wc * 32 + 8 * fq;
+        f32x4 c1[2][2], c2[2][2];
+#pragma unroll
+        for (int bj = 0; bj < 2; ++bj)
+#pragma unroll
+            for (int n = 0; n < 2; ++n) { c1[bj][n] = *(const LAS f32x4*)(XS + 512 + cl + bj * HALF + 4 * n); c2[bj][n] = *(const LAS f32x4*)(XS + 768 + cl + bj * HALF + 4 * n); }
 #pragma unroll
         for (int ai = 0; ai < 2; ++ai)
 #pragma unroll
             for (int m = 0; m < 4; ++m) {
-                bf16_t* rowp = E.ob + (size_t)(row0 + ai * HALF + m * 16) * E.ldo + col0;
+                const int row = row0 + ai * HALF + m * 16;
+                float mu, rstd; row_mu_rstd(XS, has, rl0 + ai * HALF + m * 16, mu, rstd);
+                bf16_t* rowp = E.ob + (size_t)row * E.ldo + col0;
 #pragma unroll
                 for (int bj = 0; bj < 2; ++bj) {
-                    const f32x4 v0 = acc[ai][bj][m][0], v1 = acc[ai][bj][m][1];
+                    const f32x4 v0 = (acc[ai][bj][m][0] - c1[bj][0] * mu) * rstd + c2[bj][0], v1 = (acc[ai][bj][m][1] - c1[bj][1] * mu) * rstd + c2[bj][1];
                     u32x4 w; w.x = pk2(v0[0], v0[1]); w.y = pk2(v0[2], v0[3]); w.z = pk2(v1[0], v1[1]); w.w = pk2(v1[2], v1[3]);
                     *(u32x4*)(rowp + bj * HALF) = w;
                 }
             }
     } else if constexpr (MODE == EPI_RES) {
-        const int col0 = u.pn * BM + wc * 32 + 4 * fq;
-#pragma unroll
-        for (int ai = 0; ai < 2; ++ai)
-#pragma unroll
-            for (int m = 0; m < 4; ++m) {
-                float* rowp = E.xf + (size_t)(row0 + ai * HALF + m * 16) * D + col0;
+        const int col0 = u.pn * BM + wc * 32 + 4 * fq, cl = wc * 32 + 4 * fq;
+#pragma unroll
+        for (int bt = 0; bt < 3; ++bt) {
+            const int g0 = bt * 3, ng = bt == 2 ? 2 : 3;
+            f32x4 xv[3][2][2];
+#pragma unroll
+            for (int gi = 0; gi < 3; ++gi) if (gi < ng) { const int g = g0 + gi, ai = g >> 2, m = g & 3; const float* rowp = E.xf + (size_t)(row0 + ai * HALF + m * 16) * D + col0;
 #pragma unroll
                 for (int bj = 0; bj < 2; ++bj)
 #pragma unroll
-                    for (int n = 0; n < 2; ++n) { f32x4 x = *(const f32x4*)(rowp + bj * HALF + n * 16); x = x * ALPHA + acc[ai][bj][m][n] * E.scale; *(f32x4*)(rowp + bj * HALF + n * 16) = x; }
-                asm volatile("" ::: "memory");
+                    for (int n = 0; n < 2; ++n) xv[gi][bj][n] = *(const f32x4*)(rowp + bj * HALF + n * 16); }
+#pragma unroll
+            for (int gi = 0; gi < 3; ++gi) if (gi < ng) {
+                const int g = g0 + gi, ai = g >> 2, m = g & 3;
+                const int row = row0 + ai * HALF + m * 16;
+                float mu, rstd; row_mu_rstd(XS, has, rl0 + ai * HALF + m * 16, mu, rstd);
+                float* rowp = E.xf + (size_t)row * D + col0; bf16_t* rowb = E.ybf + (size_t)row * D + col0;
+                float s1 = 0.f, s2 = 0.f;
+#pragma unroll
+                for (int bj = 0; bj < 2; ++bj)
+#pragma unroll
+                    for (int n = 0; n < 2; ++n) { f32x4 x = xv[gi][bj][n];
+                        if (has) { const f32x4 gp = *(const LAS f32x4*)(XS + 512 + cl + bj * HALF + n * 16), bp = *(const LAS f32x4*)(XS + 768 + cl + bj * HALF + n * 16); x = (x - mu) * rstd * gp + bp; }
+                        x = x * ALPHA + acc[ai][bj][m][n] * E.scale;
+                        *(f32x4*)(rowp + bj * HALF + n * 16) = x;
+                        u32x2 w; w.x = pk2(x[0], x[1]); w.y = pk2(x[2], x[3]); *(u32x2*)(rowb + bj * HALF + n * 16) = w;
+                        s1 += (x[0] + x[1]) + (x[2] + x[3]); s2 += (x[0] * x[0] + x[1] * x[1]) + (x[2] * x[2] + x[3] * x[3]); }
+                s1 += __shfl_xor(s1, 16); s1 += __shfl_xor(s1, 32); s2 += __shfl_xor(s2, 16); s2 += __shfl_xor(s2, 32);
+                if (fq == 0) { atomicAdd(E.st_out + 2 * (size_t)row, s1); atomicAdd(E.st_out + 2 * (size_t)row + 1, s2); }
             }
+            asm volatile("" ::: "memory");
+        }
     } else {
         const int colt = u.pn * BM; const int l = colt >> 10, kv = (colt >> 9) & 1, cc0 = (colt & 511) + wc * 32 + 4 * fq;
         float* of = (kv ? E.mv_out : E.mk_out) + (size_t)l * 2048 * 512;
@@ -194,6 +243,10 @@
         const char* nA = has_next ? (const char*)Ag + (size_t)nxt.pm * tstepA : cA; const char* nB = has_next ? (const char*)Btg + (size_t)nxt.pn * tstepB : cB;
         for (int t = 0; t < nt; t += 2) {
             const bool last = (t == nt - 2);
+            if (MODE != EPI_MEMKV && t == nt - 4 && E.st_in != nullptr && wid < 4) {
+                const char* gsrc = wid < 2 ? (const char*)(E.st_in + 2 * ((size_t)cur.pm * BM + wid * 128)) : (const char*)((wid == 2 ? E.v1 : E.v2) + cur.pn * BM);
+                __builtin_amdgcn_global_load_lds((const unsigned*)(gsrc + lane * 16), (LAS unsigned*)(lds + LDS_X + wid * 1024), 16, 0, 0);
+            }
             const char* a1 = cA + (size_t)(t + 1) * kstep;
             const char* a2 = last ? nA : cA + (size_t)(t + 2) * kstep; const char* b2 = last ? nB : cB + (size_t)(t + 2) * kstep;
             const char* a3 = a2 + kstep; const char* b3 = b2 + kstep;
@@ -214,7 +267,7 @@
             PG8_STAGE(PG8_SB(1, 1), b3 + hstepB, voffB);
             PG8_WAIT_V(6); PG8_BAR; PG8_MMA(1, 1, At, B1); PG8_BAR;
         }
-        gemm_epilogue<MODE>(acc, cur, wr, wc, fr, fq, E);
+        gemm_epilogue<MODE>(acc, cur, wr, wc, fr, fq, E, lds);
         if (!has_next) break;
 #pragma unroll
         for (int a = 0; a < 2; ++a)
@@ -241,7 +294,8 @@
 #undef PG8_SCHED
 }
 
-__device__ __forceinline__ void transpose_job(LAS unsigned char* lds, const float* src, int ld, int K, int c0, int ncols, bf16_t* dst, int rowmode, int drow0) {
+__device__ __forceinline__ void transpose_job(LAS unsigned char* lds, const float* src, int ld, int K, int c0, int ncols, bf16_t* dst, int rowmode, int drow0,
+                                              const float* gk, const float* bk, float* c1, float* c2) {
     LAS float* tile = (LAS float*)lds;
     int tid_ = threadIdx.x; asm volatile("" : "+v"(tid_)); const int tid = tid_;
     const int nkt = K / 64, nct = ncols / 64, ntiles = nkt * nct;
@@ -258,7 +312,20 @@
           for (int i = 0; i < 8; ++i) v[i] = tile[(k8 + i) * 65 + n];
           const int c = c0 + n0 + n; int drow;
           if (rowmode == 0) drow = drow0 + c; else drow = 256 * (c >> 7) + (c & 127) + (rowmode == 2 ? 128 : 0);
-          u32x4 w; w.x = pk2(v[0], v[1]); w.y = pk2(v[2], v[3]); w.z = pk2(v[4], v[5]); w.w = pk2(v[6], v[7]);
+          u32x4 w;
+          if (gk) {
+              const f32x4 g0 = *(const f32x4*)(gk + k0 + k8), g1 = *(const f32x4*)(gk + k0 + k8 + 4), b0 = *(const f32x4*)(bk + k0 + k8), b1 = *(const f32x4*)(bk + k0 + k8 + 4);
+              float s2 = 0.f;
+#pragma unroll
+              for (int i = 0; i < 4; ++i) { s2 += b0[i] * v[i] + b1[i] * v[4 + i]; v[i] *= g0[i]; v[4 + i] *= g1[i]; }
+              w.x = pk2(v[0], v[1]); w.y = pk2(v[2], v[3]); w.z = pk2(v[4], v[5]); w.w = pk2(v[6], v[7]);
+              float s1 = 0.f;
+#pragma unroll
+              for (int i = 0; i < 4; ++i) s1 += bflo(w[i]) + bfhi(w[i]);
+              s1 += __shfl_xor(s1, 1); s1 += __shfl_xor(s1, 2); s1 += __shfl_xor(s1, 4);
+              s2 += __shfl_xor(s2, 1); s2 += __shfl_xor(s2, 2); s2 += __shfl_xor(s2, 4);
+              if ((tid & 7) == 0) { atomicAdd(c1 + drow, s1); atomicAdd(c2 + drow, s2); }
+          } else { w.x = pk2(v[0], v[1]); w.y = pk2(v[2], v[3]); w.z = pk2(v[4], v[5]); w.w = pk2(v[6], v[7]); }
           *(u32x4*)(dst + (size_t)drow * K + k0 + k8) = w; }
         __syncthreads();
     }
@@ -275,29 +342,40 @@
 __device__ __forceinline__ void prep_phase(LAS unsigned char* lds, const Params& p) {
     unsigned char* ws = p.ws;
     for (int jb = 0; jb < 52; ++jb) {
-        const float* src; int ld, K, c0, ncols, rowmode, drow0; bf16_t* dst;
+        const float* src; int ld, K, c0, ncols, rowmode, drow0; bf16_t* dst; int li = -1; float* cv = nullptr; int cvn = 0;
         if (jb < 24) { const int lf = jb / 3, t = jb % 3;
-            if (t < 2) { src = (t == 0 ? p.in[7] : p.in[8]) + (size_t)lf * 1024 * FF; ld = FF; K = 1024; c0 = 0; ncols = FF; dst = (bf16_t*)(ws + WS_WGU) + (size_t)lf * 5632 * 1024; rowmode = 1 + t; drow0 = 0; }
+            if (t < 2) { src = (t == 0 ? p.in[7] : p.in[8]) + (size_t)lf * 1024 * FF; ld = FF; K = 1024; c0 = 0; ncols = FF; dst = (bf16_t*)(ws + WS_WGU) + (size_t)lf * 5632 * 1024; rowmode = 1 + t; drow0 = 0;
+                if (lf > 0) { li = (lf & 1) ? 3 * (lf >> 1) + 1 : 3 * (lf >> 1) - 1; cv = (float*)(ws + WS_CV_WGU) + (size_t)lf * 2 * 5632; cvn = 5632; } }
             else { src = p.in[9] + (size_t)lf * FF * 1024; ld = 1024; K = FF; c0 = 0; ncols = 1024; dst = (bf16_t*)(ws + WS_WD) + (size_t)lf * 1024 * FF; rowmode = 0; drow0 = 0; }
         } else if (jb < 44) { const int j = (jb - 24) / 10, t = (jb - 24) % 10; rowmode = 0; K = 1024;
             if (t < 4) {
                 src = p.in[12] + (size_t)j * 1024 * 4608; ld = 4608; dst = (bf16_t*)(ws + WS_HWIN) + (size_t)j * 4608 * 1024;
                 c0 = t == 0 ? 0 : (t == 1 ? 3072 : (t == 2 ? 2048 : 4096)); ncols = t == 0 ? 2048 : (t == 3 ? 512 : 1024); drow0 = (t == 0 ? 0 : (t == 1 ? 2048 : (t == 2 ? 3072 : 4096))) - c0;
+                li = 3 * (2 * j); cv = (float*)(ws + WS_CV_HWIN) + (size_t)j * 2 * 4608; cvn = 4608;
             } else if (t < 8) {
                 src = p.in[16] + (size_t)j * 1024 * 3600; ld = 3600; dst = (bf16_t*)(ws + WS_GWIN) + (size_t)j * 4096 * 1024; const int u = t - 4;
                 c0 = u == 0 ? 0 : (u == 1 ? 2048 : (u == 2 ? 1024 : 3088)); ncols = u == 3 ? 512 : 1024; drow0 = (u == 0 ? 0 : (u == 1 ? 1536 : (u == 2 ? 2560 : 3584))) - c0;
+                li = 3 * (2 * j + 1); cv = (float*)(ws + WS_CV_GWIN) + (size_t)j * 2 * 4096; cvn = 4096;
             } else { src = (t == 8 ? p.in[15] : p.in[20]) + (size_t)j * 1536 * 1024; ld = 1024; K = 1536; c0 = 0; ncols = 1024; dst = (bf16_t*)(ws + WS_WOUT) + (size_t)(2 * j + (t - 8)) * 1024 * 1536; drow0 = 0; }
         } else { const int l = (jb - 44) >> 1, kv = (jb - 44) & 1; src = (kv ? p.in[22] : p.in[21]) + (size_t)l * 1024 * 512; ld = 512; K = 1024; c0 = 0; ncols = 512; dst = (bf16_t*)(ws + WS_MEMW); rowmode = 0; drow0 = l * 1024 + kv * 512; }
-        transpose_job(lds, src, ld, K, c0, ncols, dst, rowmode, drow0);
+        const float* gk = li >= 0 ? p.in[10] + li * 1024 : nullptr; const float* bk = li >= 0 ? p.in[11] + li * 1024 : nullptr;
+        transpose_job(lds, src, ld, K, c0, ncols, dst, rowmode, drow0, gk, bk, cv, cv + cvn);
     }
     for (int j = 0; j < 2; ++j) {
         const float* gs = p.in[16] + (size_t)j * 1024 * 3600; bf16_t* gd = (bf16_t*)(ws + WS_GWIN) + (size_t)j * 4096 * 1024;
         const float* w2 = p.in[17] + (size_t)j * 16 * 512;
+        const int li = 3 * (2 * j + 1); const float* gk = p.in[10] + li * 1024; const float* bk = p.in[11] + li * 1024;
+        float* c1 = (float*)(ws + WS_CV_GWIN) + (size_t)j * 2 * 4096; float* c2 = c1 + 4096;
         for (int i = lbid() * NTHR + ltid(); i < 512 * 1024; i += gridDim.x * NTHR) {
             const int c = i >> 10, kk = i & 1023; float sacc = 0.f;
 #pragma unroll
             for (int r = 0; r < 16; ++r) sacc += gs[(size_t)kk * 3600 + 3072 + r] * w2[r * 512 + c];
-            gd[(size_t)(1024 + c) * 1024 + kk] = f2bf(sacc);
+            const bf16_t hv = f2bf(sacc * gk[kk]);
+            gd[(size_t)(1024 + c) * 1024 + kk] = hv;
+            float s1 = __uint_as_float(((unsigned)hv) << 16), s2 = sacc * bk[kk];
+#pragma unroll
+            for (int o = 32; o >= 1; o >>= 1) { s1 += __shfl_xor(s1, o); s2 += __shfl_xor(s2, o); }
+            if ((kk & 63) == 0) { atomicAdd(c1 + 1024 + c, s1); atomicAdd(c2 + 1024 + c, s2); }
         }
     }
     for (int jb = 0; jb < 5; ++jb) {
@@ -331,7 +409,7 @@
         const float rs = 1.0f / sqrtf(q * (1.0f / 1024.0f) + 1e-5f);
 #pragma unroll
         for (int i = 0; i < 4; ++i) { const f32x4 o = (v[i] - mu) * rs * g[i] + b[i]; *(f32x4*)(xr + 4 * lane + 256 * i) = o;
-            u32x2 w; w.x = pk2(o[0], o[1]); w.y = pk2(o[2], o[3]); *(u32x2*)(xn + (size_t)row * D + 4 * lane + 256 * i) = w; }
+            if (xn) { u32x2 w; w.x = pk2(o[0], o[1]); w.y = pk2(o[2], o[3]); *(u32x2*)(xn + (size_t)row * D + 4 * lane + 256 * i) = w; } }
     }
 }
 
@@ -722,9 +800,11 @@
     __syncthreads();
 }
 
-constexpr int PPL = 12;
-constexpr int NPHASE = 2 + 4 * PPL;
-constexpr int LDS_ST_OFF = 131072;
+constexpr int PPL = 9;
+constexpr int NPHASE = 2 + 4 * PPL + 1;
+constexpr int LDS_ST_OFF = 135168;
+#define WSB(off) ((bf16_t*)(p.ws + (off)))
+#define STATS(li) ((float*)(p.ws + WS_STATS) + (size_t)(li) * MROWS * 2)
 __global__ void __launch_bounds__(NTHR, 2) trunk_fwd(Params p) {
     extern __shared__ __attribute__((aligned(16))) unsigned char lds_raw[];
     LAS unsigned char* lds = (LAS unsigned char*)lds_raw;
@@ -735,28 +815,34 @@
     }
     for (int ph = p.ph_lo; ph < p.ph_hi; ++ph) {
         if (ph == 0) prep_phase(lds, p);
-        else if (ph == 1) { Epi E{EPI_MEMKV, nullptr, 0, nullptr, 0.f, p.out + O_MK, p.out + O_MV, (bf16_t*)(p.ws + WS_MKB), (bf16_t*)(p.ws + WS_MVB)};
-            gemm_phase<EPI_MEMKV>(lds, (const bf16_t*)(p.ws + WS_MEMP), 1024, (const bf16_t*)(p.ws + WS_MEMW), 2048, 4096, 1024, E); }
+        else if (ph == 1) { Epi E{EPI_MEMKV, nullptr, 0, nullptr, 0.f, p.out + O_MK, p.out + O_MV, WSB(WS_MKB), WSB(WS_MVB), nullptr, nullptr, nullptr, nullptr, nullptr};
+            gemm_phase<EPI_MEMKV>(lds, WSB(WS_MEMP), 1024, WSB(WS_MEMW), 2048, 4096, 1024, E); }
+        else if (ph == NPHASE - 1) ln_phase(p.out + O_Y, nullptr, p.in[10] + 11 * 1024, p.in[11] + 11 * 1024);
         else {
             const int layer = (ph - 2) / PPL, s = (ph - 2) % PPL, gla = layer & 1, j = layer >> 1;
-            if (s == 0 || s == 9) { const int lf = layer * 2 + (s == 9);
-                Epi E{EPI_SWIGLU, ((bf16_t*)(p.ws + WS_PROJ)), FF, nullptr, 0.f, nullptr, nullptr, nullptr, nullptr};
-                gemm_phase<EPI_SWIGLU>(lds, ((bf16_t*)(p.ws + WS_XN)), 1024, (const bf16_t*)(p.ws + WS_WGU) + (size_t)lf * 5632 * 1024, MROWS, 5632, 1024, E); }
-            else if (s == 1 || s == 10) { const int lf = layer * 2 + (s == 10);
-                Epi E{EPI_RES, nullptr, 0, (p.out + O_Y), 0.5f, nullptr, nullptr, nullptr, nullptr};
-                gemm_phase<EPI_RES>(lds, ((bf16_t*)(p.ws + WS_PROJ)), FF, (const bf16_t*)(p.ws + WS_WD) + (size_t)lf * 1024 * FF, MROWS, 1024, FF, E); }
-            else if (s == 2 || s == 8 || s == 11) { const int li = layer * 3 + (s == 2 ? 0 : (s == 8 ? 1 : 2));
-                ln_phase((p.out + O_Y), ((bf16_t*)(p.ws + WS_XN)), p.in[10] + li * 1024, p.in[11] + li * 1024); }
-            else if (s == 3) {
-                Epi E{EPI_BF16, ((bf16_t*)(p.ws + WS_PROJ)), gla ? GL_LD : HG_LD, nullptr, 0.f, nullptr, nullptr, nullptr, nullptr};
-                if (gla) gemm_phase<EPI_BF16>(lds, ((bf16_t*)(p.ws + WS_XN)), 1024, (const bf16_t*)(p.ws + WS_GWIN) + (size_t)j * 4096 * 1024, MROWS, 4096, 1024, E);
-                else gemm_phase<EPI_BF16>(lds, ((bf16_t*)(p.ws + WS_XN)), 1024, (const bf16_t*)(p.ws + WS_HWIN) + (size_t)j * 4608 * 1024, MROWS, 4608, 1024, E); }
-            else if (s == 4) mixprep_phase(lds, p, layer);
-            else if (s == 5) chain_phase(lds, p, layer);
-            else if (s == 6) { if (gla) headnorm_phase(((bf16_t*)(p.ws + WS_PROJ)), GL_LD, 2560, 1536, 32, p.in[19] + j * 1024); else headnorm_phase(((bf16_t*)(p.ws + WS_PROJ)), HG_LD, 3072, 2048, 16, p.in[14] + j * 1024); }
-            else if (s == 7) {
-                Epi E{EPI_RES, nullptr, 0, (p.out + O_Y), 1.0f, nullptr, nullptr, nullptr, nullptr};
-                gemm_phase<EPI_RES>(lds, ((bf16_t*)(p.ws + WS_PROJ)) + (gla ? 2560 : 3072), gla ? GL_LD : HG_LD, (const bf16_t*)(p.ws + WS_WOUT) + (size_t)layer * 1024 * 1536, MROWS, 1024, 1536, E); }
+            if (s == 0 || s == 7) {
+                const int lf = layer * 2 + (s == 7), li = (s == 7) ? 3 * layer + 1 : 3 * layer - 1;
+                const float* cv = (const float*)(p.ws + WS_CV_WGU) + (size_t)lf * 2 * 5632;
+                Epi E{EPI_SWIGLU, WSB(WS_PROJ), FF, nullptr, 0.f, nullptr, nullptr, nullptr, nullptr, li >= 0 ? STATS(li) : nullptr, cv, cv + 5632, nullptr, nullptr};
+                gemm_phase<EPI_SWIGLU>(lds, WSB(WS_XN), 1024, WSB(WS_WGU) + (size_t)lf * 5632 * 1024, MROWS, 5632, 1024, E); }
+            else if (s == 1 || s == 8) {
+                const int lf = layer * 2 + (s == 8), li_in = (s == 8) ? 3 * layer + 1 : 3 * layer - 1, li_out = (s == 8) ? 3 * layer + 2 : 3 * layer;
+                Epi E{EPI_RES, nullptr, 0, p.out + O_Y, 0.5f, nullptr, nullptr, nullptr, nullptr, li_in >= 0 ? STATS(li_in) : nullptr,
+                      li_in >= 0 ? p.in[10] + li_in * 1024 : nullptr, li_in >= 0 ? p.in[11] + li_in * 1024 : nullptr, STATS(li_out), WSB(WS_XN)};
+                gemm_phase<EPI_RES>(lds, WSB(WS_PROJ), FF, WSB(WS_WD) + (size_t)lf * 1024 * FF, MROWS, 1024, FF, E); }
+            else if (s == 2) {
+                const int li = 3 * layer;
+                const float* cv = gla ? (const float*)(p.ws + WS_CV_GWIN) + (size_t)j * 2 * 4096 : (const float*)(p.ws + WS_CV_HWIN) + (size_t)j * 2 * 4608;
+                Epi E{EPI_BF16, WSB(WS_PROJ), gla ? GL_LD : HG_LD, nullptr, 0.f, nullptr, nullptr, nullptr, nullptr, STATS(li), cv, cv + (gla ? 4096 : 4608), nullptr, nullptr};
+                if (gla) gemm_phase<EPI_BF16>(lds, WSB(WS_XN), 1024, WSB(WS_GWIN) + (size_t)j * 4096 * 1024, MROWS, 4096, 1024, E);
+                else gemm_phase<EPI_BF16>(lds, WSB(WS_XN), 1024, WSB(WS_HWIN) + (size_t)j * 4608 * 1024, MROWS, 4608, 1024, E); }
+            else if (s == 3) mixprep_phase(lds, p, layer);
+            else if (s == 4) chain_phase(lds, p, layer);
+            else if (s == 5) { if (gla) headnorm_phase(WSB(WS_PROJ), GL_LD, 2560, 1536, 32, p.in[19] + j * 1024); else headnorm_phase(WSB(WS_PROJ), HG_LD, 3072, 2048, 16, p.in[14] + j * 1024); }
+            else if (s == 6) {
+                const int li_in = 3 * layer;
+                Epi E{EPI_RES, nullptr, 0, p.out + O_Y, 1.0f, nullptr, nullptr, nullptr, nullptr, STATS(li_in), p.in[10] + li_in * 1024, p.in[11] + li_in * 1024, STATS(li_in + 1), WSB(WS_XN)};
+                gemm_phase<EPI_RES>(lds, WSB(WS_PROJ) + (gla ? 2560 : 3072), gla ? GL_LD : HG_LD, WSB(WS_WOUT) + (size_t)layer * 1024 * 1536, MROWS, 1024, 1536, E); }
         }
         if (ph + 1 < p.ph_hi) {
             if (ph == 0) cg::this_grid().sync();
@@ -764,6 +850,8 @@
         }
     }
 }
+#undef WSB
+#undef STATS
 
 extern "C" void kernel_launch(void* const* d_in, const int* in_sizes, int n_in, void* d_out, int out_size, void* d_ws, size_t ws_size, hipStream_t stream) {
     static int grid = 0;
@@ -782,12 +870,13 @@
     for (int i = 0; i < 23; ++i) p.in[i] = (const float*)d_in[i];
     p.out = (float*)d_out; p.ws = (unsigned char*)d_ws;
 #if ONE_LAUNCH
-    (void)hipMemsetAsync((unsigned char*)d_ws + WS_BAR, 0, 16384, stream);
+    (void)hipMemsetAsync((unsigned char*)d_ws + WS_BAR, 0, WS_ZERO_END - WS_BAR, stream);
     p.ph_lo = 0; p.ph_hi = NPHASE;
     void* args[] = {&p};
     hipError_t e = hipLaunchCooperativeKernel((const void*)trunk_fwd, dim3(grid), dim3(NTHR), args, LDS_BYTES, stream);
     if (e != hipSuccess) fprintf(stderr, "cooperative launch failed: %s (grid %d)\n", hipGetErrorString(e), grid);
 #else
+    (void)hipMemsetAsync((unsigned char*)d_ws + WS_BAR, 0, WS_ZERO_END - WS_BAR, stream);
     for (int ph = 0; ph < NPHASE; ++ph) {
         p.ph_lo = ph; p.ph_hi = ph + 1;
         hipLaunchKernelGGL(trunk_fwd, dim3(grid), dim3(NTHR), LDS_BYTES, stream, p);
```
